# Kernel tuning notes

Hardware: AMD Instinct MI355X
Metric: run time of the kernel (lower is better)

## Reference

```python
"""Conditioned hybrid decoder trunk: 4 layers of a causal hybrid stack.

Even layers: one combined input projection feeds two parallel head groups,
  A = LongNet-style dilated sliding-window attention, mixture of (window, dilation)
      pairs (128,1), (512,4), (2048,16), merged by softmax denominators, and
  B = Griffin RG-LRU recurrent branch (width-4 causal depthwise conv, block-diagonal
      gates, gated linear recurrence) multiplied by a GeLU gate branch.
  Outputs are concatenated and mapped by one output projection.
Odd layers: one combined input projection feeds
  C = sliding-window (128) grouped-query attention with learned per-head sinks,
      computed in banded 128-query blocks, and
  D = S5-style complex-diagonal MIMO state-space layer (ZOH, associative scan) + GLU.
  Outputs are concatenated and mapped by one output projection.
Every layer: RMSNorm pre-norm + adaLN shift/scale/gate from conditioning c for both the
mixer and the gated ConvFFN channel mixer (causal depthwise conv width 3). Final RMSNorm.

Inputs:  x (BATCH, SEQ, D_MODEL) f32, c (BATCH, D_MODEL) f32, positions (BATCH, SEQ) int32,
         plus all parameters (see setup_inputs).
Output:  (BATCH, SEQ, D_MODEL).
"""
import math
import jax, jax.numpy as jnp
from jax import lax

D_MODEL = 2048
BATCH = 4
SEQ = 2048
DEPTH = 4

N_EVEN = (DEPTH + 1) // 2
N_ODD = DEPTH // 2
BLOCK = 128
ROPE_THETA = 10000.0
NORM_EPS = 1e-6

A_HEAD_DIM = 128
A_HEADS = D_MODEL // 2 // A_HEAD_DIM
A_WIDTH = A_HEADS * A_HEAD_DIM
A_PATTERNS = ((128, 1), (512, 4), (2048, 16))
B_WIDTH = D_MODEL // 2
B_BLOCKS = 8
B_BLOCK_DIM = B_WIDTH // B_BLOCKS
B_CONV = 4
LRU_C = 8.0
EVEN_IN = 3 * A_WIDTH + 2 * B_WIDTH
EVEN_MIX = A_WIDTH + B_WIDTH

C_HEAD_DIM = 64
C_HEADS = D_MODEL // 2 // C_HEAD_DIM
C_KV_HEADS = C_HEADS // 8
C_GROUP = C_HEADS // C_KV_HEADS
C_WIDTH = C_HEADS * C_HEAD_DIM
C_KV_WIDTH = C_KV_HEADS * C_HEAD_DIM
C_WINDOW = 128
D_WIDTH = D_MODEL // 2
D_GROUP_DIM = 16
D_GROUPS = D_WIDTH // D_GROUP_DIM
D_STATE = 64
ODD_IN = C_WIDTH + 2 * C_KV_WIDTH + D_WIDTH
ODD_MIX = C_WIDTH + D_WIDTH

D_FF = ((8 * D_MODEL // 3 + 127) // 128) * 128
FFN_CONV = 3


F32 = jnp.float32


def rmsnorm(x, g):
    x32 = x.astype(F32)
    y = x32 * lax.rsqrt(jnp.mean(x32 * x32, axis=-1, keepdims=True) + NORM_EPS)
    return (y * g.astype(F32)).astype(x.dtype)


def modulate(h, shift, scale):
    return (h.astype(F32) * (1.0 + scale[:, None]) + shift[:, None]).astype(h.dtype)


def rope(x, positions):
    half = x.shape[-1] // 2
    inv = ROPE_THETA ** (-jnp.arange(half, dtype=F32) / half)
    ang = positions.astype(F32)[..., None] * inv
    cos, sin = jnp.cos(ang)[:, :, None, :], jnp.sin(ang)[:, :, None, :]
    x1, x2 = x[..., :half].astype(F32), x[..., half:].astype(F32)
    return jnp.concatenate([x1 * cos - x2 * sin, x2 * cos + x1 * sin], axis=-1)


def causal_dwconv(x, w, b):
    k, s = w.shape[0], x.shape[1]
    xp = jnp.pad(x, ((0, 0), (k - 1, 0), (0, 0)))
    out = b
    for i in range(k):
        out = out + w[i] * xp[:, i:i + s]
    return out


def linear_scan(a, b):
    def combine(l, r):
        al, bl = l
        ar, br = r
        return ar * al, ar * bl + br
    _, h = lax.associative_scan(combine, (a, b), axis=1)
    return h


def banded_window_attention(q, k, v, max_dist):
    '''Causal window softmax attention in banded query blocks.
    q: (N, R, L, Dh) (R query heads share one k/v head), k, v: (N, L, Dh).
    Query t attends keys t-max_dist .. t. Returns normalised output (N, R, L, Dh)
    and log-sum-exp of the scores (N, R, L).'''
    n, r, l, dh = q.shape
    blk = min(BLOCK, l)
    nb = l // blk
    pad = -(-max_dist // blk) * blk
    span = pad + blk
    kp = jnp.pad(k.astype(F32), ((0, 0), (pad, 0), (0, 0)))
    vp = jnp.pad(v.astype(F32), ((0, 0), (pad, 0), (0, 0)))
    idx = jnp.arange(nb)[:, None] * blk + jnp.arange(span)[None, :]
    kb, vb = kp[:, idx], vp[:, idx]
    qb = q.astype(F32).reshape(n, r, nb, blk, dh)
    s = jnp.einsum('nrbqd,nbkd->nrbqk', qb, kb) * (dh ** -0.5)
    qi = jnp.arange(blk)[:, None]
    kj = jnp.arange(span)[None, :]
    dist = qi + pad - kj
    kpos = jnp.arange(nb)[:, None, None] * blk + kj[None] - pad
    valid = (dist >= 0) & (dist <= max_dist) & (kpos >= 0)
    s = jnp.where(valid, s, -jnp.inf)
    m = jnp.max(s, axis=-1, keepdims=True)
    p = jnp.exp(s - m)
    den = jnp.sum(p, axis=-1)
    o = jnp.einsum('nrbqk,nbkd->nrbqd', p, vb) / den[..., None]
    lse = m[..., 0] + jnp.log(den)
    return o.reshape(n, r, l, dh), lse.reshape(n, r, l)


def dilated_window_attention(q, k, v):
    b, s, h, dh = q.shape
    outs, lses = [], []
    for window, dil in A_PATTERNS:
        l = s // dil
        def to_sub(t):
            return t.reshape(b, l, dil, h, dh).transpose(0, 2, 3, 1, 4).reshape(b * dil * h, l, dh)
        o, lse = banded_window_attention(to_sub(q)[:, None], to_sub(k), to_sub(v), window // dil)
        outs.append(o.reshape(b, dil, h, l, dh).transpose(0, 3, 1, 2, 4).reshape(b, s, h, dh))
        lses.append(lse.reshape(b, dil, h, l).transpose(0, 3, 1, 2).reshape(b, s, h))
    w = jax.nn.softmax(jnp.stack(lses, axis=0), axis=0)
    return jnp.einsum('pbsh,pbshd->bshd', w, jnp.stack(outs, axis=0))


def rg_lru(xb, conv_w, conv_b, ga_w, ga_b, gx_w, gx_b, lam):
    b, s, _ = xb.shape
    xc = causal_dwconv(xb.astype(F32), conv_w.astype(F32), conv_b.astype(F32))
    xh = xc.reshape(b, s, B_BLOCKS, B_BLOCK_DIM)
    r = jax.nn.sigmoid(jnp.einsum('bshi,hij->bshj', xh, ga_w.astype(F32)).reshape(b, s, B_WIDTH) + ga_b.astype(F32))
    i = jax.nn.sigmoid(jnp.einsum('bshi,hij->bshj', xh, gx_w.astype(F32)).reshape(b, s, B_WIDTH) + gx_b.astype(F32))
    log_a = -LRU_C * r * jax.nn.softplus(-lam.astype(F32))
    a = jnp.exp(log_a)
    mult = jnp.sqrt(-jnp.expm1(2.0 * log_a))
    return linear_scan(a, mult * (i * xc))


def sink_window_attention(q, k, v, sinks):
    b, s, _, dh = q.shape
    qg = q.reshape(b, s, C_KV_HEADS, C_GROUP, dh).transpose(0, 2, 3, 1, 4).reshape(b * C_KV_HEADS, C_GROUP, s, dh)
    kg = k.transpose(0, 2, 1, 3).reshape(b * C_KV_HEADS, s, dh)
    vg = v.transpose(0, 2, 1, 3).reshape(b * C_KV_HEADS, s, dh)
    o, lse = banded_window_attention(qg, kg, vg, C_WINDOW - 1)
    sink = sinks.astype(F32).reshape(1, C_KV_HEADS, C_GROUP, 1)
    keep = jax.nn.sigmoid(lse.reshape(b, C_KV_HEADS, C_GROUP, s) - sink)
    o = o.reshape(b, C_KV_HEADS, C_GROUP, s, dh) * keep[..., None]
    return o.transpose(0, 3, 1, 2, 4).reshape(b, s, C_WIDTH)


def s5_ssm(u, a_re, a_im, b_re, b_im, c_re, c_im, d_skip, log_dt, glu_w, glu_b):
    b, s, _ = u.shape
    u32 = u.astype(F32).reshape(b, s, D_GROUPS, D_GROUP_DIM)
    lam = lax.complex(a_re.astype(F32), a_im.astype(F32))
    dt = jnp.exp(log_dt.astype(F32))[:, None]
    a_bar = jnp.exp(lam * dt)
    b_mat = lax.complex(b_re.astype(F32), b_im.astype(F32))
    b_bar = ((a_bar - 1.0) / lam)[..., None] * b_mat
    bu = jnp.einsum('bsgc,gpc->bsgp', u32.astype(jnp.complex64), b_bar)
    state = linear_scan(jnp.broadcast_to(a_bar, bu.shape), bu)
    c_mat = lax.complex(c_re.astype(F32), c_im.astype(F32))
    y = jnp.einsum('bsgp,gcp->bsgc', state, c_mat).real + d_skip.astype(F32).reshape(D_GROUPS, D_GROUP_DIM) * u32
    z = jax.nn.gelu(y.reshape(b, s, D_WIDTH))
    return z * jax.nn.sigmoid(z @ glu_w.astype(F32) + glu_b.astype(F32))


def even_mixer(h, positions, w_in, conv_w, conv_b, ga_w, ga_b, gx_w, gx_b, lam, w_out):
    b, s, _ = h.shape
    proj = h @ w_in
    q, k, v, xb, yb = jnp.split(proj, [A_WIDTH, 2 * A_WIDTH, 3 * A_WIDTH, 3 * A_WIDTH + B_WIDTH], axis=-1)
    q = rope(q.reshape(b, s, A_HEADS, A_HEAD_DIM), positions)
    k = rope(k.reshape(b, s, A_HEADS, A_HEAD_DIM), positions)
    attn = dilated_window_attention(q, k, v.reshape(b, s, A_HEADS, A_HEAD_DIM)).reshape(b, s, A_WIDTH)
    lru = rg_lru(xb, conv_w, conv_b, ga_w, ga_b, gx_w, gx_b, lam) * jax.nn.gelu(yb.astype(F32))
    return jnp.concatenate([attn, lru], axis=-1).astype(h.dtype) @ w_out


def odd_mixer(h, positions, w_in, sinks, a_re, a_im, b_re, b_im, c_re, c_im, d_skip, log_dt, glu_w, glu_b, w_out):
    b, s, _ = h.shape
    proj = h @ w_in
    q, k, v, u = jnp.split(proj, [C_WIDTH, C_WIDTH + C_KV_WIDTH, C_WIDTH + 2 * C_KV_WIDTH], axis=-1)
    q = rope(q.reshape(b, s, C_HEADS, C_HEAD_DIM), positions)
    k = rope(k.reshape(b, s, C_KV_HEADS, C_HEAD_DIM), positions)
    attn = sink_window_attention(q, k, v.reshape(b, s, C_KV_HEADS, C_HEAD_DIM), sinks)
    ssm = s5_ssm(u, a_re, a_im, b_re, b_im, c_re, c_im, d_skip, log_dt, glu_w, glu_b)
    return jnp.concatenate([attn, ssm], axis=-1).astype(h.dtype) @ w_out


def conv_ffn(h, w_in, conv_w, conv_b, w_out):
    u = causal_dwconv((h @ w_in).astype(F32), conv_w.astype(F32), conv_b.astype(F32))
    g, v = jnp.split(u, 2, axis=-1)
    return (jax.nn.gelu(g) * v).astype(h.dtype) @ w_out


def setup_inputs(seed: int = 0) -> dict:
    key = jax.random.key(seed)
    ks = iter(jax.random.split(key, 48))

    def nrm(shape, scale):
        return scale * jax.random.normal(next(ks), shape, F32)

    def unif(shape, lo, hi):
        return jax.random.uniform(next(ks), shape, F32, lo, hi)

    x = nrm((BATCH, SEQ, D_MODEL), 1.0)
    c = nrm((BATCH, D_MODEL), 1.0)
    positions = (jax.random.randint(next(ks), (BATCH, 1), 0, 1024, dtype=jnp.int32)
                 + jnp.arange(SEQ, dtype=jnp.int32)[None, :])
    gate_offset = jnp.repeat(jnp.array([0.0, 0.0, 1.0, 0.0, 0.0, 1.0], F32), D_MODEL)
    ada_w = nrm((DEPTH, D_MODEL, 6 * D_MODEL), 0.1 * D_MODEL ** -0.5)
    ada_b = nrm((DEPTH, 6 * D_MODEL), 0.02) + gate_offset
    norm_mix = 1.0 + nrm((DEPTH, D_MODEL), 0.05)
    norm_ffn = 1.0 + nrm((DEPTH, D_MODEL), 0.05)
    norm_final = 1.0 + nrm((D_MODEL,), 0.05)

    ev_w_in = nrm((N_EVEN, D_MODEL, EVEN_IN), D_MODEL ** -0.5)
    ev_conv_w = nrm((N_EVEN, B_CONV, B_WIDTH), B_CONV ** -0.5)
    ev_conv_b = nrm((N_EVEN, B_WIDTH), 0.02)
    ev_gate_a_w = nrm((N_EVEN, B_BLOCKS, B_BLOCK_DIM, B_BLOCK_DIM), B_BLOCK_DIM ** -0.5)
    ev_gate_a_b = nrm((N_EVEN, B_WIDTH), 0.02)
    ev_gate_x_w = nrm((N_EVEN, B_BLOCKS, B_BLOCK_DIM, B_BLOCK_DIM), B_BLOCK_DIM ** -0.5)
    ev_gate_x_b = nrm((N_EVEN, B_WIDTH), 0.02)
    a_pow_c = unif((N_EVEN, B_WIDTH), 0.9, 0.999)
    a_base = a_pow_c ** (1.0 / LRU_C)
    ev_lambda = jnp.log(a_base) - jnp.log1p(-a_base)
    ev_w_out = nrm((N_EVEN, EVEN_MIX, D_MODEL), EVEN_MIX ** -0.5)

    od_w_in = nrm((N_ODD, D_MODEL, ODD_IN), D_MODEL ** -0.5)
    od_sinks = 3.0 + nrm((N_ODD, C_HEADS), 1.0)
    od_a_re = -0.5 + nrm((N_ODD, D_GROUPS, D_STATE), 0.01)
    od_a_im = math.pi * jnp.arange(D_STATE, dtype=F32) + nrm((N_ODD, D_GROUPS, D_STATE), 0.01)
    od_b_re = nrm((N_ODD, D_GROUPS, D_STATE, D_GROUP_DIM), (2.0 * D_GROUP_DIM) ** -0.5)
    od_b_im = nrm((N_ODD, D_GROUPS, D_STATE, D_GROUP_DIM), (2.0 * D_GROUP_DIM) ** -0.5)
    od_c_re = nrm((N_ODD, D_GROUPS, D_GROUP_DIM, D_STATE), (2.0 * D_STATE) ** -0.5)
    od_c_im = nrm((N_ODD, D_GROUPS, D_GROUP_DIM, D_STATE), (2.0 * D_STATE) ** -0.5)
    od_d = nrm((N_ODD, D_WIDTH), 0.5)
    od_log_dt = unif((N_ODD, D_GROUPS), math.log(1e-3), math.log(1e-1))
    od_glu_w = nrm((N_ODD, D_WIDTH, D_WIDTH), D_WIDTH ** -0.5)
    od_glu_b = nrm((N_ODD, D_WIDTH), 0.02)
    od_w_out = nrm((N_ODD, ODD_MIX, D_MODEL), ODD_MIX ** -0.5)

    ffn_w_in = nrm((DEPTH, D_MODEL, 2 * D_FF), D_MODEL ** -0.5)
    ffn_conv_w = nrm((DEPTH, FFN_CONV, 2 * D_FF), FFN_CONV ** -0.5)
    ffn_conv_b = nrm((DEPTH, 2 * D_FF), 0.02)
    ffn_w_out = nrm((DEPTH, D_FF, D_MODEL), D_FF ** -0.5)

    return {'x': x, 'c': c, 'positions': positions,
            'ada_w': ada_w, 'ada_b': ada_b, 'norm_mix': norm_mix, 'norm_ffn': norm_ffn, 'norm_final': norm_final,
            'ev_w_in': ev_w_in, 'ev_conv_w': ev_conv_w, 'ev_conv_b': ev_conv_b,
            'ev_gate_a_w': ev_gate_a_w, 'ev_gate_a_b': ev_gate_a_b, 'ev_gate_x_w': ev_gate_x_w, 'ev_gate_x_b': ev_gate_x_b,
            'ev_lambda': ev_lambda, 'ev_w_out': ev_w_out,
            'od_w_in': od_w_in, 'od_sinks': od_sinks, 'od_a_re': od_a_re, 'od_a_im': od_a_im,
            'od_b_re': od_b_re, 'od_b_im': od_b_im, 'od_c_re': od_c_re, 'od_c_im': od_c_im,
            'od_d': od_d, 'od_log_dt': od_log_dt, 'od_glu_w': od_glu_w, 'od_glu_b': od_glu_b, 'od_w_out': od_w_out,
            'ffn_w_in': ffn_w_in, 'ffn_conv_w': ffn_conv_w, 'ffn_conv_b': ffn_conv_b, 'ffn_w_out': ffn_w_out}


def reference(x, c, positions, ada_w, ada_b, norm_mix, norm_ffn, norm_final,
              ev_w_in, ev_conv_w, ev_conv_b, ev_gate_a_w, ev_gate_a_b, ev_gate_x_w, ev_gate_x_b, ev_lambda, ev_w_out,
              od_w_in, od_sinks, od_a_re, od_a_im, od_b_re, od_b_im, od_c_re, od_c_im, od_d, od_log_dt,
              od_glu_w, od_glu_b, od_w_out,
              ffn_w_in, ffn_conv_w, ffn_conv_b, ffn_w_out):
    cond = jax.nn.silu(c.astype(F32))
    for layer in range(DEPTH):
        mod = cond @ ada_w[layer].astype(F32) + ada_b[layer].astype(F32)
        sh1, sc1, g1, sh2, sc2, g2 = jnp.split(mod, 6, axis=-1)
        h = modulate(rmsnorm(x, norm_mix[layer]), sh1, sc1)
        if layer % 2 == 0:
            e = layer // 2
            y = even_mixer(h, positions, ev_w_in[e], ev_conv_w[e], ev_conv_b[e], ev_gate_a_w[e], ev_gate_a_b[e],
                           ev_gate_x_w[e], ev_gate_x_b[e], ev_lambda[e], ev_w_out[e])
        else:
            o = layer // 2
            y = odd_mixer(h, positions, od_w_in[o], od_sinks[o], od_a_re[o], od_a_im[o], od_b_re[o], od_b_im[o],
                          od_c_re[o], od_c_im[o], od_d[o], od_log_dt[o], od_glu_w[o], od_glu_b[o], od_w_out[o])
        x = x + (g1[:, None] * y.astype(F32)).astype(x.dtype)
        h = modulate(rmsnorm(x, norm_ffn[layer]), sh2, sc2)
        f = conv_ffn(h, ffn_w_in[layer], ffn_conv_w[layer], ffn_conv_b[layer], ffn_w_out[layer])
        x = x + (g2[:, None] * f.astype(F32)).astype(x.dtype)
    return rmsnorm(x, norm_final)
```

## Files before the change

### kernel.hip

```cpp
#include <hip/hip_runtime.h>
#include <cstdio>
#include <cstdint>
namespace pg8 {
#define PG8_LAS __attribute__((address_space(3)))
typedef unsigned short bf16_t;
typedef short bf16x8 __attribute__((ext_vector_type(8)));
typedef float f32x4 __attribute__((ext_vector_type(4)));
typedef unsigned u32x4 __attribute__((ext_vector_type(4)));
typedef unsigned u32x2 __attribute__((ext_vector_type(2)));
constexpr int BM = 256, BK = 64, HALF = 128, HTB = HALF * BK * 2  , STAGE_BYTES = 8 * HTB, NXCD = 8, WGM = 8;

__host__ __device__ __forceinline__ int lds_byte(int r, int c) { const int st = (r >> 4) * 2 + (c >> 5), rr = r & 15, cc = c & 31, ob = rr * 64 + cc * 2; return st * 1024 + (ob ^ (((ob >> 9) & 1) << 5)); }
__host__ __device__ __forceinline__ void stage_rc(int b, int& R, int& C) { const int st = b / 1024, sb = b % 1024, swz = sb ^ (((sb >> 9) & 1) << 5); R = (st >> 1) * 16 + swz / 64; C = (st & 1) * 32 + (swz % 64) / 2; }
__host__ __device__ __forceinline__ int perm32(int rho) { const int n = rho >> 4, i = rho & 15; return 8 * (i >> 2) + 4 * n + (i & 3); }

struct Unit { int pm, pn; };
struct Gemm { const bf16_t* A; const bf16_t* Bt; int M, N, K; };

struct StaticOrder {
    int nM, nN, nwg, G, c;
    __host__ __device__ __forceinline__ void init(int M, int N, int G_, int c_) { nM = M / BM; nN = N / BM; nwg = nM * nN; G = G_; c = c_; }
    __host__ __device__ __forceinline__ bool next(int i, Unit& u) const {
        const long L = (long)i * G + c; if (L >= nwg) return false;
        int wgid = (int)L; { const int q = nwg / NXCD, r = nwg % NXCD, xcd = wgid % NXCD, off = wgid / NXCD; wgid = (xcd < r ? xcd * (q + 1) : r * (q + 1) + (xcd - r) * q) + off; }
        const int nig = WGM * nN, gid = wgid / nig, fm = gid * WGM, gsz = (nM - fm) < WGM ? (nM - fm) : WGM;
        u.pm = fm + ((wgid % nig) % gsz); u.pn = (wgid % nig) / gsz; return true;
    }
    __device__ __forceinline__ void a_ready(const Unit&) const {}
    __device__ __forceinline__ void done(const Unit&) const {}
};

__device__ __forceinline__ unsigned cvt_pk_bf16(float lo, float hi) { unsigned r; asm volatile("v_cvt_pk_bf16_f32 %0, %1, %2" : "=v"(r) : "v"(lo), "v"(hi)); return r; }
__device__ __forceinline__ u32x4 pack8(const f32x4 a, const f32x4 b) { u32x4 w; w.x = cvt_pk_bf16(a[0], a[1]); w.y = cvt_pk_bf16(a[2], a[3]); w.z = cvt_pk_bf16(b[0], b[1]); w.w = cvt_pk_bf16(b[2], b[3]); return w; }
__device__ __forceinline__ float bf_lo(unsigned w) { return __uint_as_float(w << 16); }
__device__ __forceinline__ float bf_hi(unsigned w) { return __uint_as_float(w & 0xffff0000u); }
__device__ __forceinline__ float gelu_tanh(float x) {
    const float u = x * (0.7978845608f + 0.0356774081f * x * x);
    const float e = __builtin_amdgcn_exp2f(-2.885390082f * u);
    return x * __builtin_amdgcn_rcpf(1.0f + e);
}
__device__ __forceinline__ f32x4 gelu4(const f32x4 v) { return (f32x4){gelu_tanh(v[0]), gelu_tanh(v[1]), gelu_tanh(v[2]), gelu_tanh(v[3])}; }
__device__ __forceinline__ float sigmoidf_fast(float x) { return __builtin_amdgcn_rcpf(1.0f + __builtin_amdgcn_exp2f(-1.4426950409f * x)); }

__device__ __forceinline__ void build_rtab(const float* ssp, int row_base, PG8_LAS float* rtab, int wr, int wc, int fr, int fq) {
    const int t = (wr * 4 + wc) * 64 + fq * 16 + fr, row = t >> 1, hf = t & 1; const float* p = ssp + (size_t)(row_base + row) * 32 + 16 * hf;
    const f32x4 p0 = *(const f32x4*)p, p1 = *(const f32x4*)(p + 4), p2 = *(const f32x4*)(p + 8), p3 = *(const f32x4*)(p + 12);
    float s = (((p0[0] + p0[1]) + (p0[2] + p0[3])) + ((p1[0] + p1[1]) + (p1[2] + p1[3]))) + (((p2[0] + p2[1]) + (p2[2] + p2[3])) + ((p3[0] + p3[1]) + (p3[2] + p3[3])));
    s += __shfl_xor(s, 1);
    if (hf == 0) rtab[row] = rsqrtf(s * (1.0f / 2048.0f) + 1e-6f);
    asm volatile("s_waitcnt lgkmcnt(0)" ::: "memory"); __builtin_amdgcn_s_barrier(); asm volatile("" ::: "memory");
}

struct EpiStore {
    static constexpr bool PERM = true, AFTER_DRAIN = false;
    bf16_t* O; int ldc;
    __device__ __forceinline__ void operator()(const f32x4 (&acc)[2][2][4][2], const Unit& u, int wr, int wc, int fr, int fq) const {
        const int row0 = u.pm * BM + wr * 64 + fr, col0 = u.pn * BM + wc * 32 + 8 * fq;
#pragma unroll
        for (int ai = 0; ai < 2; ++ai)
#pragma unroll
            for (int m = 0; m < 4; ++m) { bf16_t* rowp = O + (size_t)(row0 + ai * HALF + m * 16) * ldc + col0;
#pragma unroll
                for (int bj = 0; bj < 2; ++bj) *(u32x4*)(rowp + bj * HALF) = pack8(acc[ai][bj][m][0], acc[ai][bj][m][1]); }
    }
};

struct EpiEvenIn {
    static constexpr bool PERM = true, AFTER_DRAIN = false;
    bf16_t *Q; const float *cosT, *sinT; float qscale; const float *ss, *cv; PG8_LAS float* rtab;
    __device__ __forceinline__ void operator()(const f32x4 (&acc)[2][2][4][2], const Unit& u, int wr, int wc, int fr, int fq) const {
        const int row0 = u.pm * BM + wr * 64 + fr;
        build_rtab(ss, u.pm * BM, rtab, wr, wc, fr, fq);
        f32x4 cv4[2][2];
#pragma unroll
        for (int bj = 0; bj < 2; ++bj)
#pragma unroll
            for (int n = 0; n < 2; ++n) cv4[bj][n] = *(const f32x4*)(cv + (size_t)(u.pm >> 3) * 5120 + u.pn * BM + bj * HALF + wc * 32 + 8 * fq + 4 * n);
        if (u.pn < 8) {
            bf16_t* dst = Q + (size_t)(u.pn >> 2) * (8u << 20); const float sc = (u.pn < 4) ? qscale : 1.0f;
            const int head = (u.pn & 3) * 2 + (wc >> 1), i0 = (wc & 1) * 32 + 8 * fq;
#pragma unroll
            for (int ai = 0; ai < 2; ++ai) {
#pragma unroll
              for (int mh = 0; mh < 2; ++mh) {
                f32x4 cs[2][4];
#pragma unroll
                for (int m2 = 0; m2 < 2; ++m2) { const int m = m2; const size_t tr = (size_t)(row0 + ai * HALF + (2 * mh + m2) * 16) * 64 + i0;
                    cs[m][0] = *(const f32x4*)(cosT + tr); cs[m][1] = *(const f32x4*)(cosT + tr + 4); cs[m][2] = *(const f32x4*)(sinT + tr); cs[m][3] = *(const f32x4*)(sinT + tr + 4); }
#pragma unroll
                for (int m2 = 0; m2 < 2; ++m2) { const int m = 2 * mh + m2; const int row = row0 + ai * HALF + m * 16; const float rrm = rtab[wr * 64 + ai * HALF + m * 16 + fr];
                    const f32x4 c0 = cs[m2][0], c1 = cs[m2][1], s0 = cs[m2][2], s1 = cs[m2][3];
                    const f32x4 a0 = acc[ai][0][m][0] * rrm + cv4[0][0], a1 = acc[ai][0][m][1] * rrm + cv4[0][1], b0 = acc[ai][1][m][0] * rrm + cv4[1][0], b1 = acc[ai][1][m][1] * rrm + cv4[1][1];
                    const f32x4 o10 = (a0 * c0 - b0 * s0) * sc, o11 = (a1 * c1 - b1 * s1) * sc, o20 = (b0 * c0 + a0 * s0) * sc, o21 = (b1 * c1 + a1 * s1) * sc;
                    bf16_t* rp = dst + (size_t)row * 1024 + head * 128 + i0;
                    *(u32x4*)(rp) = pack8(o10, o11); *(u32x4*)(rp + 64) = pack8(o20, o21); } } }
        } else {
            const int sel = (u.pn - 8) >> 2; bf16_t* dst = Q + (size_t)(u.pn >> 2) * (8u << 20); const int col0 = (u.pn & 3) * 256 + wc * 32 + 8 * fq;
#pragma unroll
            for (int ai = 0; ai < 2; ++ai)
#pragma unroll
                for (int m = 0; m < 4; ++m) { bf16_t* rowp = dst + (size_t)(row0 + ai * HALF + m * 16) * 1024 + col0; const float rrm = rtab[wr * 64 + ai * HALF + m * 16 + fr];
#pragma unroll
                    for (int bj = 0; bj < 2; ++bj) { f32x4 v0 = acc[ai][bj][m][0] * rrm + cv4[bj][0], v1 = acc[ai][bj][m][1] * rrm + cv4[bj][1];
                        if (sel == 2) { v0 = gelu4(v0); v1 = gelu4(v1); }
                        *(u32x4*)(rowp + bj * HALF) = pack8(v0, v1); } }
        }
    }
};

struct EpiOddIn {
    static constexpr bool PERM = true, AFTER_DRAIN = false;
    bf16_t *Q, *K, *V, *U; const float *cosT, *sinT; float qscale; const float *ss, *cv; PG8_LAS float* rtab;
    __device__ __forceinline__ void operator()(const f32x4 (&acc)[2][2][4][2], const Unit& u, int wr, int wc, int fr, int fq) const {
        const int row0 = u.pm * BM + wr * 64 + fr;
        build_rtab(ss, u.pm * BM, rtab, wr, wc, fr, fq);
        f32x4 cv4[2][2];
#pragma unroll
        for (int bj = 0; bj < 2; ++bj)
#pragma unroll
            for (int n = 0; n < 2; ++n) cv4[bj][n] = *(const f32x4*)(cv + (size_t)(u.pm >> 3) * 2304 + u.pn * BM + bj * HALF + wc * 32 + 8 * fq + 4 * n);
        if (u.pn < 4 || (u.pn == 4 && wc < 2)) {
            const bool isq = u.pn < 4; const float sc = isq ? qscale : 1.0f;
            bf16_t* dst = isq ? Q + (u.pn * 4 + wc) * 64 : K + wc * 64; const int pitch = isq ? 1024 : 128;
#pragma unroll
            for (int ai = 0; ai < 2; ++ai) {
#pragma unroll
              for (int mh = 0; mh < 2; ++mh) {
                f32x4 cs[2][4];
#pragma unroll
                for (int m2 = 0; m2 < 2; ++m2) { const int m = m2; const size_t tr = (size_t)(row0 + ai * HALF + (2 * mh + m2) * 16) * 32 + 8 * fq;
                    cs[m][0] = *(const f32x4*)(cosT + tr); cs[m][1] = *(const f32x4*)(cosT + tr + 4); cs[m][2] = *(const f32x4*)(sinT + tr); cs[m][3] = *(const f32x4*)(sinT + tr + 4); }
#pragma unroll
                for (int m2 = 0; m2 < 2; ++m2) { const int m = 2 * mh + m2; const int row = row0 + ai * HALF + m * 16; const float rrm = rtab[wr * 64 + ai * HALF + m * 16 + fr];
                    const f32x4 c0 = cs[m2][0], c1 = cs[m2][1], s0 = cs[m2][2], s1 = cs[m2][3];
                    const f32x4 a0 = acc[ai][0][m][0] * rrm + cv4[0][0], a1 = acc[ai][0][m][1] * rrm + cv4[0][1], b0 = acc[ai][1][m][0] * rrm + cv4[1][0], b1 = acc[ai][1][m][1] * rrm + cv4[1][1];
                    const f32x4 o10 = (a0 * c0 - b0 * s0) * sc, o11 = (a1 * c1 - b1 * s1) * sc, o20 = (b0 * c0 + a0 * s0) * sc, o21 = (b1 * c1 + a1 * s1) * sc;
                    bf16_t* rp = dst + (size_t)row * pitch + 8 * fq;
                    *(u32x4*)(rp) = pack8(o10, o11); *(u32x4*)(rp + 32) = pack8(o20, o21); } } }
        } else if (u.pn == 4) {
#pragma unroll
            for (int ai = 0; ai < 2; ++ai)
#pragma unroll
                for (int m = 0; m < 4; ++m) { bf16_t* rowp = V + (size_t)(row0 + ai * HALF + m * 16) * 128 + (wc - 2) * 32 + 8 * fq; const float rrm = rtab[wr * 64 + ai * HALF + m * 16 + fr];
#pragma unroll
                    for (int bj = 0; bj < 2; ++bj) *(u32x4*)(rowp + bj * 64) = pack8(acc[ai][bj][m][0] * rrm + cv4[bj][0], acc[ai][bj][m][1] * rrm + cv4[bj][1]); }
        } else {
            const int col0 = (u.pn - 5) * 256 + wc * 32 + 8 * fq;
#pragma unroll
            for (int ai = 0; ai < 2; ++ai)
#pragma unroll
                for (int m = 0; m < 4; ++m) { bf16_t* rowp = U + ((size_t)(col0 >> 4) * 8192 + (size_t)(row0 + ai * HALF + m * 16)) * 16 + (col0 & 8); const float rrm = rtab[wr * 64 + ai * HALF + m * 16 + fr];
#pragma unroll
                    for (int bj = 0; bj < 2; ++bj) *(u32x4*)(rowp + (size_t)bj * 8 * 8192 * 16) = pack8(acc[ai][bj][m][0] * rrm + cv4[bj][0], acc[ai][bj][m][1] * rrm + cv4[bj][1]); }
        }
    }
};

struct EpiResid {
    static constexpr bool PERM = true, AFTER_DRAIN = false;
    const float* base; float* out; const float* gate; bf16_t* Hn; const float* gn; const float* scn; float* ssn;
    __device__ __forceinline__ void operator()(const f32x4 (&acc)[2][2][4][2], const Unit& u, int wr, int wc, int fr, int fq) const {
        const int row0 = u.pm * BM + wr * 64 + fr, col0 = u.pn * BM + wc * 32 + 8 * fq; const float* gp = gate + (size_t)(u.pm >> 3) * 12288 + col0;
        f32x4 gv[2][2], an[2][2];
#pragma unroll
        for (int bj = 0; bj < 2; ++bj)
#pragma unroll
            for (int n = 0; n < 2; ++n) { gv[bj][n] = *(const f32x4*)(gp + bj * HALF + n * 4);
                an[bj][n] = Hn ? *(const f32x4*)(gn + col0 + bj * HALF + n * 4) * (1.0f + *(const f32x4*)(scn + (size_t)(u.pm >> 3) * 12288 + col0 + bj * HALF + n * 4)) : (f32x4){0.f, 0.f, 0.f, 0.f}; }
#pragma unroll
        for (int ai = 0; ai < 2; ++ai) {
#pragma unroll
          for (int mh = 0; mh < 2; ++mh) {
            f32x4 bs[2][2][2];
#pragma unroll
            for (int m2 = 0; m2 < 2; ++m2) { const size_t off = (size_t)(row0 + ai * HALF + (2 * mh + m2) * 16) * 2048 + col0;
#pragma unroll
                for (int bj = 0; bj < 2; ++bj) { bs[m2][bj][0] = *(const f32x4*)(base + off + bj * HALF); bs[m2][bj][1] = *(const f32x4*)(base + off + bj * HALF + 4); } }
#pragma unroll
            for (int m2 = 0; m2 < 2; ++m2) { const int m = 2 * mh + m2; const int row = row0 + ai * HALF + m * 16; const size_t off = (size_t)row * 2048 + col0; float s2 = 0.f;
#pragma unroll
                for (int bj = 0; bj < 2; ++bj) {
                    const f32x4 o0 = bs[m2][bj][0] + gv[bj][0] * acc[ai][bj][m][0], o1 = bs[m2][bj][1] + gv[bj][1] * acc[ai][bj][m][1];
                    *(f32x4*)(out + off + bj * HALF) = o0; *(f32x4*)(out + off + bj * HALF + 4) = o1;
                    if (Hn) { s2 += ((o0[0] * o0[0] + o0[1] * o0[1]) + (o0[2] * o0[2] + o0[3] * o0[3])) + ((o1[0] * o1[0] + o1[1] * o1[1]) + (o1[2] * o1[2] + o1[3] * o1[3]));
                        *(u32x4*)(Hn + off + bj * HALF) = pack8(o0 * an[bj][0], o1 * an[bj][1]); } }
                if (Hn) { s2 += __shfl_xor(s2, 16); s2 += __shfl_xor(s2, 32); if (fq == 0) ssn[(size_t)row * 32 + u.pn * 4 + wc] = s2; }
            }
          }
        }
    }
};

struct EpiGlu {
    static constexpr bool PERM = true, AFTER_DRAIN = false;
    const bf16_t* Z; bf16_t* MIX; const float* gb;
    __device__ __forceinline__ void operator()(const f32x4 (&acc)[2][2][4][2], const Unit& u, int wr, int wc, int fr, int fq) const {
        const int row0 = u.pm * BM + wr * 64 + fr, col0 = u.pn * BM + wc * 32 + 8 * fq;
        f32x4 bv[2][2];
#pragma unroll
        for (int bj = 0; bj < 2; ++bj)
#pragma unroll
            for (int n = 0; n < 2; ++n) bv[bj][n] = *(const f32x4*)(gb + col0 + bj * HALF + 4 * n);
#pragma unroll
        for (int ai = 0; ai < 2; ++ai) {
#pragma unroll
          for (int mh = 0; mh < 2; ++mh) {
            u32x4 zq[2][2];
#pragma unroll
            for (int m2 = 0; m2 < 2; ++m2)
#pragma unroll
                for (int bj = 0; bj < 2; ++bj) zq[m2][bj] = *(const u32x4*)(Z + (size_t)(row0 + ai * HALF + (2 * mh + m2) * 16) * 1024 + col0 + bj * HALF);
#pragma unroll
            for (int m2 = 0; m2 < 2; ++m2) { const int m = 2 * mh + m2; const size_t row = (size_t)(row0 + ai * HALF + m * 16);
#pragma unroll
                for (int bj = 0; bj < 2; ++bj) { const u32x4 zr = zq[m2][bj];
                    const f32x4 v0 = acc[ai][bj][m][0] + bv[bj][0], v1 = acc[ai][bj][m][1] + bv[bj][1];
                    const f32x4 z0 = (f32x4){bf_lo(zr.x), bf_hi(zr.x), bf_lo(zr.y), bf_hi(zr.y)}, z1 = (f32x4){bf_lo(zr.z), bf_hi(zr.z), bf_lo(zr.w), bf_hi(zr.w)};
                    const f32x4 o0 = (f32x4){z0[0] * sigmoidf_fast(v0[0]), z0[1] * sigmoidf_fast(v0[1]), z0[2] * sigmoidf_fast(v0[2]), z0[3] * sigmoidf_fast(v0[3])};
                    const f32x4 o1 = (f32x4){z1[0] * sigmoidf_fast(v1[0]), z1[1] * sigmoidf_fast(v1[1]), z1[2] * sigmoidf_fast(v1[2]), z1[3] * sigmoidf_fast(v1[3])};
                    *(u32x4*)(MIX + row * 2048 + 1024 + col0 + bj * HALF) = pack8(o0, o1); } } } }
    }
};

__device__ __forceinline__ float dpp_ror1(float v) { return __builtin_bit_cast(float, __builtin_amdgcn_update_dpp(0, __builtin_bit_cast(int, v), 0x121, 0xf, 0xf, false)); }
__device__ __forceinline__ float dpp_ror2(float v) { return __builtin_bit_cast(float, __builtin_amdgcn_update_dpp(0, __builtin_bit_cast(int, v), 0x122, 0xf, 0xf, false)); }
__device__ __forceinline__ float dpp_shr1(float old, float v) { return __builtin_bit_cast(float, __builtin_amdgcn_update_dpp(__builtin_bit_cast(int, old), __builtin_bit_cast(int, v), 0x111, 0xf, 0xf, false)); }
__device__ __forceinline__ float dpp_shr2(float old, float v) { return __builtin_bit_cast(float, __builtin_amdgcn_update_dpp(__builtin_bit_cast(int, old), __builtin_bit_cast(int, v), 0x112, 0xf, 0xf, false)); }
struct EpiFfnIn {
    static constexpr bool PERM = true, AFTER_DRAIN = false;
    bf16_t* ACT; float* halo_first; float* halo_last; const float* cw; const float* cb; PG8_LAS float* exch; const float *ss, *cv;
    __device__ __forceinline__ void operator()(f32x4 (&acc)[2][2][4][2], const Unit& u, int wr, int wc, int fr, int fq) const {
        asm volatile("" : "+v"(fr), "+v"(fq));
        const int jj0 = wc * 32 + 8 * fq, jcol = u.pn * 128 + jj0;
        build_rtab(ss, u.pm * BM, exch + 1536, wr, wc, fr, fq);
        {
            f32x4 cv4[2][2];
#pragma unroll
            for (int bj = 0; bj < 2; ++bj)
#pragma unroll
                for (int n = 0; n < 2; ++n) cv4[bj][n] = *(const f32x4*)(cv + (size_t)(u.pm >> 3) * 11008 + u.pn * BM + bj * HALF + jj0 + 4 * n);
#pragma unroll
            for (int ai = 0; ai < 2; ++ai)
#pragma unroll
                for (int m = 0; m < 4; ++m) { const float r = exch[1536 + ai * HALF + wr * 64 + m * 16 + fr];
#pragma unroll
                    for (int bj = 0; bj < 2; ++bj)
#pragma unroll
                        for (int n = 0; n < 2; ++n) acc[ai][bj][m][n] = acc[ai][bj][m][n] * r + cv4[bj][n]; }
        }
        if (fr >= 14) { const int r2 = fr - 14;
#pragma unroll
            for (int bj = 0; bj < 2; ++bj)
#pragma unroll
                for (int n = 0; n < 2; ++n) {
                    *(PG8_LAS f32x4*)(exch + ((wr * 2 + r2) * 2 + bj) * 128 + jj0 + 4 * n) = acc[0][bj][3][n];
                    if (wr == 0) *(PG8_LAS f32x4*)(exch + ((2 * 2 + r2) * 2 + bj) * 128 + jj0 + 4 * n) = acc[1][bj][3][n];
                    else *(f32x4*)(halo_last + ((size_t)(u.pm * 2 + r2) * 2 + bj) * 5504 + jcol + 4 * n) = acc[1][bj][3][n];
                } }
        if (wr == 0 && fr < 2) {
#pragma unroll
            for (int bj = 0; bj < 2; ++bj)
#pragma unroll
                for (int n = 0; n < 2; ++n) *(f32x4*)(halo_first + ((size_t)(u.pm * 2 + fr) * 2 + bj) * 5504 + jcol + 4 * n) = acc[0][bj][0][n]; }
        asm volatile("s_waitcnt lgkmcnt(0)" ::: "memory"); __builtin_amdgcn_s_barrier(); asm volatile("" ::: "memory");
        const bool seq_start = (u.pm & 7) == 0;
#pragma unroll
        for (int n = 0; n < 2; ++n) {
            f32x4 w0[2], w1[2], w2[2], bb[2];
#pragma unroll
            for (int bj = 0; bj < 2; ++bj) { const int col = bj * 5504 + jcol + 4 * n;
                w0[bj] = *(const f32x4*)(cw + col); w1[bj] = *(const f32x4*)(cw + 11008 + col); w2[bj] = *(const f32x4*)(cw + 22016 + col); bb[bj] = *(const f32x4*)(cb + col); }
#pragma unroll
            for (int ai = 0; ai < 2; ++ai) {
                f32x4 prev[2];
                const int slot = 2 * ai + wr - 1;
#pragma unroll
                for (int bj = 0; bj < 2; ++bj) prev[bj] = (slot >= 0) ? *(const PG8_LAS f32x4*)(exch + ((slot * 2 + (fr & 1)) * 2 + bj) * 128 + jj0 + 4 * n) : (f32x4){0.f, 0.f, 0.f, 0.f};
#pragma unroll
                for (int m = 0; m < 4; ++m) {
                    f32x4 cv[2];
#pragma unroll
                    for (int bj = 0; bj < 2; ++bj) { const f32x4 cur = acc[ai][bj][m][n]; f32x4 o;
#pragma unroll
                        for (int q = 0; q < 4; ++q) { const float um1 = dpp_shr1(dpp_ror1(prev[bj][q]), cur[q]), um2 = dpp_shr2(dpp_ror2(prev[bj][q]), cur[q]);
                            o[q] = bb[bj][q] + w0[bj][q] * um2 + w1[bj][q] * um1 + w2[bj][q] * cur[q]; }
                        cv[bj] = o; prev[bj] = cur; }
                    const f32x4 o0 = gelu4(cv[0]) * cv[1];
                    const bool skip = (ai == 0 && m == 0) && wr == 0 && fr < 2 && !seq_start;
                    if (!skip) { u32x2 w; w.x = cvt_pk_bf16(o0[0], o0[1]); w.y = cvt_pk_bf16(o0[2], o0[3]); *(u32x2*)(ACT + (size_t)(u.pm * BM + ai * HALF + wr * 64 + m * 16 + fr) * 5504 + jcol + 4 * n) = w; }
                }
            }
        }
    }
};
template <class Epi, class Sched, bool ALIGN_EPI = false, bool SP2 = false>
__device__ __forceinline__ void gemm_phase(PG8_LAS unsigned char* lds, const Gemm g, const Sched& S, const Epi& E, int tid_in) {
    int tid = tid_in; asm volatile("" : "+v"(tid));
    const int wid = __builtin_amdgcn_readfirstlane(tid >> 6), lane = tid & 63, wr = wid >> 2, wc = wid & 3, fr = lane & 15, fq = lane >> 4;
    const int K = g.K, nt = K / BK;
    unsigned voffA[2], voffB[2];
#pragma unroll
    for (int i = 0; i < 2; ++i) { int R, C; stage_rc(tid * 16 + i * 8192, R, C); const int Rb = Epi::PERM ? ((R & ~31) + perm32(R & 31)) : R;
        voffA[i] = (unsigned)(R * K + C) * 2u; voffB[i] = (unsigned)(Rb * K + C) * 2u; }
    const size_t kstep = (size_t)(BK * 2);
    const size_t hstep = (size_t)HALF * K * 2;
    const size_t tstep = 2 * hstep;
    const unsigned ldsw = (unsigned)wid * 1024u;
    const int aoff = lds_byte(wr * 64 + fr, fq * 8), boff = lds_byte(wc * 32 + fr, fq * 8);
#define PG8_SA(b, h) (((b) * 2 + (h)) * HTB)
#define PG8_SB(b, h) ((4 + (b) * 2 + (h)) * HTB)
#define PG8_STAGE(bufoff, gbase, voff) do { _Pragma("unroll") for (int _i = 0; _i < 2; ++_i) \
        __builtin_amdgcn_global_load_lds((const unsigned*)((const char*)(gbase) + (voff)[_i]), (PG8_LAS unsigned*)(lds + (bufoff) + ldsw + _i * 8192), 16, 0, 0); } while (0)
#define PG8_LDA(dst, b, h) do { _Pragma("unroll") for (int m = 0; m < 4; ++m) _Pragma("unroll") for (int k = 0; k < 2; ++k) dst[m][k] = *(const PG8_LAS bf16x8*)(lds + PG8_SA(b, h) + aoff + m * 2048 + k * 1024); } while (0)
#define PG8_LDB(dst, b, h) do { _Pragma("unroll") for (int n = 0; n < 2; ++n) _Pragma("unroll") for (int k = 0; k < 2; ++k) dst[n][k] = *(const PG8_LAS bf16x8*)(lds + PG8_SB(b, h) + boff + n * 2048 + k * 1024); } while (0)
#define PG8_MMA(ai, bj, At, Bt) do { __builtin_amdgcn_s_setprio(1); _Pragma("unroll") for (int m = 0; m < 4; ++m) _Pragma("unroll") for (int n = 0; n < 2; ++n) _Pragma("unroll") for (int k = 0; k < 2; ++k) \
        acc[ai][bj][m][n] = __builtin_amdgcn_mfma_f32_16x16x32_bf16(Bt[n][k], At[m][k], acc[ai][bj][m][n], 0, 0, 0); __builtin_amdgcn_s_setprio(0); } while (0)
#define PG8_WAIT_V(n) asm volatile("s_waitcnt vmcnt(" #n ")" ::: "memory")
#define PG8_WAIT_L(n) asm volatile("s_waitcnt lgkmcnt(" #n ")" ::: "memory")
#define PG8_BAR __builtin_amdgcn_s_barrier()
#define PG8_SCHED __builtin_amdgcn_sched_barrier(0)
    Unit cur, nxt; int ui = 0;
    if (!S.next(0, cur)) return;
    f32x4 acc[2][2][4][2];
#pragma unroll
    for (int a = 0; a < 2; ++a)
#pragma unroll
        for (int b = 0; b < 2; ++b)
#pragma unroll
            for (int m = 0; m < 4; ++m)
#pragma unroll
                for (int n = 0; n < 2; ++n) acc[a][b][m][n] = (f32x4){0.f, 0.f, 0.f, 0.f};
    bf16x8 At[4][2], B0[2][2], B1[2][2];
    const char* cA = (const char*)g.A + (size_t)cur.pm * tstep; const char* cB = (const char*)g.Bt + (size_t)cur.pn * tstep;
    S.a_ready(cur);
    if constexpr (SP2) {
        PG8_STAGE(PG8_SB(0, 0), cB, voffB); PG8_STAGE(PG8_SB(0, 1), cB + hstep, voffB); PG8_STAGE(PG8_SA(0, 0), cA, voffA); PG8_STAGE(PG8_SA(0, 1), cA + hstep, voffA);
        if (wr == 1) PG8_BAR;
        PG8_WAIT_V(2); PG8_BAR;
        PG8_STAGE(PG8_SB(1, 0), cB + kstep, voffB); PG8_STAGE(PG8_SA(1, 0), cA + kstep, voffA); PG8_STAGE(PG8_SB(1, 1), cB + hstep + kstep, voffB);
        PG8_WAIT_V(6); PG8_BAR;
    } else {
        PG8_STAGE(PG8_SB(0, 0), cB, voffB); PG8_STAGE(PG8_SA(0, 0), cA, voffA); PG8_STAGE(PG8_SB(0, 1), cB + hstep, voffB); PG8_STAGE(PG8_SA(0, 1), cA + hstep, voffA);
        if (wr == 1) PG8_BAR;
        PG8_WAIT_V(4); PG8_BAR;
        PG8_STAGE(PG8_SB(1, 0), cB + kstep, voffB); PG8_STAGE(PG8_SA(1, 0), cA + kstep, voffA); PG8_STAGE(PG8_SB(1, 1), cB + hstep + kstep, voffB);
        PG8_WAIT_V(6); PG8_BAR;
    }
    for (;;) {
        const bool has_next = S.next(ui + 1, nxt);
        const char* nA = has_next ? (const char*)g.A + (size_t)nxt.pm * tstep : cA; const char* nB = has_next ? (const char*)g.Bt + (size_t)nxt.pn * tstep : cB;
        for (int t = 0; t < nt; t += 2) {
            const bool last = (t == nt - 2);
            const char* a1 = cA + (size_t)(t + 1) * kstep;
            const char* a2 = last ? nA : cA + (size_t)(t + 2) * kstep; const char* b2 = last ? nB : cB + (size_t)(t + 2) * kstep;
            const char* a3 = a2 + kstep; const char* b3 = b2 + kstep;
            if (last && has_next) S.a_ready(nxt);
            if constexpr (SP2) {
            PG8_LDB(B0, 0, 0); PG8_LDB(B1, 0, 1); PG8_SCHED; PG8_LDA(At, 0, 0); PG8_STAGE(PG8_SA(1, 1), a1 + hstep, voffA);
            PG8_WAIT_V(8); PG8_WAIT_L(0); PG8_BAR; PG8_MMA(0, 0, At, B0); PG8_MMA(0, 1, At, B1); PG8_BAR; PG8_SCHED;
            PG8_LDA(At, 0, 1); PG8_STAGE(PG8_SB(0, 0), b2, voffB); PG8_STAGE(PG8_SB(0, 1), b2 + hstep, voffB); PG8_STAGE(PG8_SA(0, 0), a2, voffA);
            PG8_WAIT_V(8); PG8_WAIT_L(0); PG8_BAR; PG8_MMA(1, 0, At, B0); PG8_MMA(1, 1, At, B1); PG8_BAR; PG8_SCHED;
            PG8_LDB(B0, 1, 0); PG8_LDB(B1, 1, 1); PG8_SCHED; PG8_LDA(At, 1, 0); PG8_STAGE(PG8_SA(0, 1), a2 + hstep, voffA);
            PG8_WAIT_V(8); PG8_WAIT_L(0); PG8_BAR; PG8_MMA(0, 0, At, B0); PG8_MMA(0, 1, At, B1); PG8_BAR; PG8_SCHED;
            PG8_LDA(At, 1, 1); PG8_STAGE(PG8_SB(1, 0), b3, voffB); PG8_STAGE(PG8_SB(1, 1), b3 + hstep, voffB); PG8_STAGE(PG8_SA(1, 0), a3, voffA);
            PG8_WAIT_V(8); PG8_WAIT_L(0); PG8_BAR; PG8_MMA(1, 0, At, B0); PG8_MMA(1, 1, At, B1); PG8_BAR; PG8_SCHED;
            } else {
            PG8_LDB(B0, 0, 0); PG8_SCHED; PG8_LDA(At, 0, 0); PG8_STAGE(PG8_SA(1, 1), a1 + hstep, voffA);
            PG8_WAIT_L(8); PG8_BAR; PG8_WAIT_L(0); PG8_MMA(0, 0, At, B0); PG8_BAR; PG8_SCHED;
            PG8_LDB(B1, 0, 1); PG8_STAGE(PG8_SB(0, 0), b2, voffB);
            PG8_BAR; PG8_WAIT_L(0); PG8_MMA(0, 1, At, B1); PG8_BAR;
            PG8_LDA(At, 0, 1); PG8_STAGE(PG8_SA(0, 0), a2, voffA);
            PG8_BAR; PG8_WAIT_L(0); PG8_MMA(1, 0, At, B0); PG8_BAR; PG8_SCHED;
            PG8_STAGE(PG8_SB(0, 1), b2 + hstep, voffB);
            PG8_WAIT_V(6); PG8_BAR; PG8_MMA(1, 1, At, B1); PG8_BAR;
            PG8_LDB(B0, 1, 0); PG8_SCHED; PG8_LDA(At, 1, 0); PG8_STAGE(PG8_SA(0, 1), a2 + hstep, voffA);
            PG8_WAIT_L(8); PG8_BAR; PG8_WAIT_L(0); PG8_MMA(0, 0, At, B0); PG8_BAR; PG8_SCHED;
            PG8_LDB(B1, 1, 1); PG8_STAGE(PG8_SB(1, 0), b3, voffB);
            PG8_BAR; PG8_WAIT_L(0); PG8_MMA(0, 1, At, B1); PG8_BAR;
            PG8_LDA(At, 1, 1); PG8_STAGE(PG8_SA(1, 0), a3, voffA);
            PG8_BAR; PG8_WAIT_L(0); PG8_MMA(1, 0, At, B0); PG8_BAR; PG8_SCHED;
            PG8_STAGE(PG8_SB(1, 1), b3 + hstep, voffB);
            PG8_WAIT_V(6); PG8_BAR; PG8_MMA(1, 1, At, B1); PG8_BAR;
            }
        }
        if constexpr (ALIGN_EPI) { if (wr == 0) PG8_BAR; }
        if constexpr (!Epi::AFTER_DRAIN) { E(acc, cur, wr, wc, fr, fq); S.done(cur); }
        if (!has_next) break;
#pragma unroll
        for (int a = 0; a < 2; ++a)
#pragma unroll
            for (int b = 0; b < 2; ++b)
#pragma unroll
                for (int m = 0; m < 4; ++m)
#pragma unroll
                    for (int n = 0; n < 2; ++n) acc[a][b][m][n] = (f32x4){0.f, 0.f, 0.f, 0.f};
        cur = nxt; cA = nA; cB = nB; ++ui;
        if constexpr (ALIGN_EPI) { if (wr == 1) PG8_BAR; }
    }
    PG8_WAIT_V(0);
    if constexpr (!ALIGN_EPI) { if (wr == 0) PG8_BAR; }
    PG8_BAR;
    if constexpr (Epi::AFTER_DRAIN) { E.fused(acc, cur, wr, wc, fr, fq, lds, wid, lane); S.done(cur); }
#undef PG8_SA
#undef PG8_SB
#undef PG8_STAGE
#undef PG8_LDA
#undef PG8_LDB
#undef PG8_MMA
#undef PG8_WAIT_V
#undef PG8_WAIT_L
#undef PG8_BAR
#undef PG8_SCHED
}
}

constexpr int DM = 2048, NB = 4, SEQ = 2048, MT = NB * SEQ, NLAYER = 4;
constexpr int EVEN_IN = 5120, ODD_IN = 2304, DFF = 5504, DFF2 = 11008;
constexpr float LOG2E = 1.4426950408889634f;
constexpr float QSCALE_A = 0.08838834764831845f * LOG2E;
constexpr float QSCALE_C = 0.125f * LOG2E;
enum { I_X = 0, I_C, I_POS, I_ADA_W, I_ADA_B, I_NORM_MIX, I_NORM_FFN, I_NORM_FINAL,
       I_EV_W_IN, I_EV_CONV_W, I_EV_CONV_B, I_EV_GA_W, I_EV_GA_B, I_EV_GX_W, I_EV_GX_B, I_EV_LAMBDA, I_EV_W_OUT,
       I_OD_W_IN, I_OD_SINKS, I_OD_A_RE, I_OD_A_IM, I_OD_B_RE, I_OD_B_IM, I_OD_C_RE, I_OD_C_IM, I_OD_D, I_OD_LOG_DT, I_OD_GLU_W, I_OD_GLU_B, I_OD_W_OUT,
       I_FFN_W_IN, I_FFN_CONV_W, I_FFN_CONV_B, I_FFN_W_OUT, N_INPUTS };
constexpr size_t MiB = 1u << 20;
constexpr size_t WS_CTL = 0, CTL_ZERO_BYTES = 2 * MiB;
constexpr size_t WS_SS = 516 * MiB;
constexpr size_t WS_CVEC = 524288;
constexpr int CV_EVIN = 0, CV_ODIN = 2 * 4 * 5120, CV_FFIN = CV_ODIN + 2 * 4 * 2304;
constexpr int CV_TOTAL = CV_FFIN + 4 * 4 * 11008;
constexpr size_t WS_CVPART = 526 * MiB;
constexpr size_t WS_MOD = 11 * MiB;
constexpr size_t WS_COSA = 2 * MiB, WS_SINA = 4 * MiB, WS_COSC = 6 * MiB, WS_SINC = 7 * MiB;
constexpr size_t WS_S5T = 8 * MiB;
constexpr size_t WS_WGATE = 10 * MiB;
constexpr size_t WS_W_EVIN = 12 * MiB, WS_W_EVOUT = 52 * MiB, WS_W_ODIN = 68 * MiB, WS_W_ODOUT = 86 * MiB, WS_W_GLU = 102 * MiB, WS_W_FFIN = 106 * MiB, WS_W_FFOUT = 278 * MiB;
constexpr size_t WS_H = 364 * MiB, WS_MIX = 396 * MiB, WS_Q = 428 * MiB, WS_K = 444 * MiB, WS_V = 460 * MiB, WS_XB = 476 * MiB, WS_YB = 492 * MiB;
constexpr size_t WS_XC = 508 * MiB, WS_LA = 540 * MiB, WS_LB = 572 * MiB, WS_UFF = 604 * MiB, WS_ACT = 776 * MiB, WS_END = 862 * MiB;
constexpr size_t WS_HALO_F = 508 * MiB, WS_HALO_L = 512 * MiB;
constexpr int CW_BAR = 4096;
constexpr int RING_BYTES = 131072, LDSCTL_OFF = 143360, LDS_BYTES = 147456;

#define GAS __attribute__((address_space(1)))
#define LAS __attribute__((address_space(3)))
typedef unsigned short bf16;
typedef float f32x4 __attribute__((ext_vector_type(4)));
typedef float f32x2 __attribute__((ext_vector_type(2)));
typedef unsigned u32x4 __attribute__((ext_vector_type(4)));
typedef unsigned u32x2 __attribute__((ext_vector_type(2)));
#define LDS_WAIT() asm volatile("s_waitcnt lgkmcnt(0)" ::: "memory")
using pg8::cvt_pk_bf16; using pg8::bf_lo; using pg8::bf_hi; using pg8::gelu_tanh;
__device__ __forceinline__ float wave_sum(float v) {
#pragma unroll
    for (int o = 1; o < 64; o <<= 1) v += __shfl_xor(v, o);
    return v;
}
__device__ __forceinline__ unsigned short f2bf(float f) { return (unsigned short)(cvt_pk_bf16(f, 0.f) & 0xffffu); }
__device__ __forceinline__ float bf2f(unsigned short b) { return __uint_as_float(((unsigned)b) << 16); }

struct Params { const float* in[N_INPUTS]; float* out; unsigned char* ws; int lo, hi, li, pad; };
typedef const __attribute__((address_space(4))) Params* KP;
#define KPREF(P, kp0) KP kp_ = (kp0); asm volatile("" : "+s"(kp_)); const __attribute__((address_space(4))) Params& P = *kp_
#define PHASE_IDS() int tid; asm volatile("v_mbcnt_lo_u32_b32 %0, -1, 0\n\tv_mbcnt_hi_u32_b32 %0, -1, %0" : "=v"(tid)); tid += kwave_ * 64;     const int lane = tid & 63, wave = __builtin_amdgcn_readfirstlane(tid >> 6); int bx = blockIdx.x; asm volatile("" : "+s"(bx)); const int G = gridDim.x; (void)lane; (void)wave; (void)G
#define FRESH_IDS() int ftid; asm volatile("v_mbcnt_lo_u32_b32 %0, -1, 0\n\tv_mbcnt_hi_u32_b32 %0, -1, %0" : "=v"(ftid)); const int flane = ftid, fwave = kwave; ftid += kwave * 64; int fbx = blockIdx.x; asm volatile("" : "+s"(fbx)); (void)flane; (void)fwave
#ifndef TAIL_INPROJ
#define TAIL_INPROJ 1
#endif
#define XB_TMO      128
#define XB_XCNT(j)  (256  + 64 * (j))
#define XB_XSUB(j)  (1280 + 64 * (j))
#define XB_XGEN(j)  (2304 + 64 * (j))
#define XB_TOP      3328
#define XB_TOPGEN   3392
#define XCD_BAR_WORDS 3456
#define XB_SPIN_CAP (1u << 18)
#define LAS __attribute__((address_space(3)))

__device__ __forceinline__ unsigned xb_ld(unsigned* p)              { return __hip_atomic_load(p, __ATOMIC_RELAXED, __HIP_MEMORY_SCOPE_AGENT); }
__device__ __forceinline__ unsigned xb_add(unsigned* p, unsigned v) { return __hip_atomic_fetch_add(p, v, __ATOMIC_RELAXED, __HIP_MEMORY_SCOPE_AGENT); }
__device__ __forceinline__ unsigned xb_xcc_id() { return (unsigned)__builtin_amdgcn_s_getreg((3 << 11) | 20) & 0xFu; }
#define XB_SPIN(cond, bar) do { unsigned _sp = 0; while (cond) { __builtin_amdgcn_s_sleep(1); \
    if ((++_sp & 255u) == 0u) { if (xb_ld(&(bar)[XB_TMO])) break; if (_sp > XB_SPIN_CAP) { atomicAdd(&(bar)[XB_TMO], 1u); break; } } } } while (0)

struct XcdBarrier {
    unsigned* bar; unsigned x; unsigned w0;
    volatile LAS unsigned* st;
};

__device__ __forceinline__ XcdBarrier xcd_barrier_post(unsigned* bar, volatile LAS unsigned* st) {
    XcdBarrier b; b.bar = bar; b.x = xb_xcc_id(); b.st = st;
    if (threadIdx.x == 0) (void)xb_add(&bar[XB_XCNT(b.x)], 1u);
    b.w0 = 0u;
    return b;
}
__device__ __forceinline__ void xcd_barrier_complete(unsigned* bar, unsigned x, unsigned& nloc, unsigned& nx) {
    const unsigned G = gridDim.x * gridDim.y * gridDim.z;
    unsigned sum, cnt, mine, sp = 0u;
    for (;;) {
        sum = 0u; cnt = 0u; mine = 0u;
#pragma unroll
        for (unsigned j = 0; j < 16; ++j) { const unsigned c = xb_ld(&bar[XB_XCNT(j)]); sum += c; cnt += (c > 0u) ? 1u : 0u; mine = (j == x) ? c : mine; }
        if (sum == G) break;
        __builtin_amdgcn_s_sleep(1);
        if ((++sp & 255u) == 0u) { if (xb_ld(&bar[XB_TMO])) break; if (sp > XB_SPIN_CAP) { atomicAdd(&bar[XB_TMO], 1u); break; } }
    }
    nloc = mine > 0u ? mine : 1u; nx = cnt > 0u ? cnt : 1u;
}

__device__ __forceinline__ void xcd_barrier(const XcdBarrier& b) {
    asm volatile("s_waitcnt vmcnt(0)" ::: "memory");
    __syncthreads();
    if (b.w0 != 0u && __builtin_amdgcn_mbcnt_hi(~0u, __builtin_amdgcn_mbcnt_lo(~0u, 0u)) == 0u) {
        unsigned* bar = b.bar;
        __builtin_amdgcn_s_waitcnt(0);
        unsigned nloc = b.st[0], nx = b.st[1];
        if (nloc == 0u) { xcd_barrier_complete(bar, b.x, nloc, nx); b.st[0] = nloc; b.st[1] = nx; }
        const unsigned old = xb_add(&bar[XB_XSUB(b.x)], 1u);
        const unsigned gen = old / nloc;
        if (old + 1u == (gen + 1u) * nloc) {
            __builtin_amdgcn_fence(__ATOMIC_RELEASE, "agent");
            asm volatile("s_waitcnt vmcnt(0)" ::: "memory");
            const unsigned og = xb_add(&bar[XB_TOP], 1u);
            const unsigned tg = og / nx;
            if (og + 1u == (tg + 1u) * nx) xb_add(&bar[XB_TOPGEN], 1u);
            else XB_SPIN(xb_ld(&bar[XB_TOPGEN]) == tg, bar);
            __builtin_amdgcn_fence(__ATOMIC_ACQUIRE, "agent");
            xb_add(&bar[XB_XGEN(b.x)], 1u);
            asm volatile("s_waitcnt vmcnt(0)" ::: "memory");
        } else {
            XB_SPIN(xb_ld(&bar[XB_XGEN(b.x)]) == gen, bar);
            __builtin_amdgcn_fence(__ATOMIC_ACQUIRE, "agent");
            asm volatile("s_waitcnt vmcnt(0)" ::: "memory");
        }
    }
    __syncthreads();
}
__device__ __forceinline__ void sincos_rev(double ang, float& s, float& c) {
    double rev = ang * 0.15915494309189535; rev -= floor(rev); const float fr = (float)rev;
    s = __builtin_amdgcn_sinf(fr); c = __builtin_amdgcn_cosf(fr);
}

constexpr size_t WS_S5TT = 604 * MiB, WS_S5T2 = 690 * MiB, WS_S5A32 = 707 * MiB;
__device__ __forceinline__ void s5_pre(KP kp0, LAS unsigned char* lds, int og, int tid) { KPREF(P, kp0);
    LAS float* apr = (LAS float*)lds; LAS float* api = apr + 33 * 64;
    LAS float* bbr = api + 33 * 64; LAS float* bbi = bbr + 1024;
    LAS float* cre = bbi + 1024; LAS float* cim = cre + 1024;
    LAS float* kern = cim + 1024;
    const int o = og >> 6, g = og & 63;
    const float dt = expf(P.in[I_OD_LOG_DT][og]);
    __syncthreads();
    for (int idx = tid; idx < 33 * 64; idx += 512) { const int k = idx >> 6, p = idx & 63; const float are = P.in[I_OD_A_RE][og * 64 + p], aim = P.in[I_OD_A_IM][og * 64 + p];
        const float er = expf((float)k * are * dt); float s, c; sincos_rev((double)k * (double)aim * (double)dt, s, c); apr[idx] = er * c; api[idx] = er * s; }
    for (int idx = tid; idx < 1024; idx += 512) { cre[idx] = P.in[I_OD_C_RE][(size_t)og * 1024 + idx]; cim[idx] = P.in[I_OD_C_IM][(size_t)og * 1024 + idx]; }
    __syncthreads();
    for (int idx = tid; idx < 1024; idx += 512) { const int p = idx >> 4; const float are = P.in[I_OD_A_RE][og * 64 + p], aim = P.in[I_OD_A_IM][og * 64 + p];
        const float xr = apr[64 + p] - 1.0f, xi = api[64 + p], den = 1.0f / (are * are + aim * aim), cr = (xr * are + xi * aim) * den, ci = (xi * are - xr * aim) * den;
        const float br = P.in[I_OD_B_RE][(size_t)og * 1024 + idx], bi = P.in[I_OD_B_IM][(size_t)og * 1024 + idx];
        bbr[idx] = cr * br - ci * bi; bbi[idx] = cr * bi + ci * br; }
    if (tid < 64) ((f32x2*)(P.ws + WS_S5A32))[og * 64 + tid] = (f32x2){apr[32 * 64 + tid], api[32 * 64 + tid]};
    __syncthreads();
    {
        const int pair = tid & 255, cp = pair >> 4, c = pair & 15, kh = tid >> 8; float acc[16];
#pragma unroll
        for (int kk = 0; kk < 16; ++kk) acc[kk] = 0.f;
        for (int p = 0; p < 64; ++p) { const float gr = cre[cp * 64 + p] * bbr[p * 16 + c] - cim[cp * 64 + p] * bbi[p * 16 + c], gi = cre[cp * 64 + p] * bbi[p * 16 + c] + cim[cp * 64 + p] * bbr[p * 16 + c];
#pragma unroll
            for (int kk = 0; kk < 16; ++kk) acc[kk] += gr * apr[(16 * kh + kk) * 64 + p] - gi * api[(16 * kh + kk) * 64 + p]; }
#pragma unroll
        for (int kk = 0; kk < 16; ++kk) kern[(16 * kh + kk) * 256 + pair] = acc[kk];
    }
    __syncthreads();
    bf16* TT = (bf16*)(P.ws + WS_S5TT) + (size_t)og * 512 * 640; bf16* T2 = (bf16*)(P.ws + WS_S5T2) + (size_t)og * 128 * 512;
    for (int idx = tid; idx < 512 * 64; idx += 512) { const int n = idx >> 6, ic = idx & 63, i = ic >> 1, ch = ic & 1, j = n >> 4, cp = n & 15; float v[8];
#pragma unroll
        for (int cc = 0; cc < 8; ++cc) v[cc] = (j >= i) ? kern[(j - i) * 256 + cp * 16 + 8 * ch + cc] : 0.f;
        u32x4 w; w.x = cvt_pk_bf16(v[0], v[1]); w.y = cvt_pk_bf16(v[2], v[3]); w.z = cvt_pk_bf16(v[4], v[5]); w.w = cvt_pk_bf16(v[6], v[7]);
        *(u32x4*)(TT + (size_t)n * 640 + i * 16 + 8 * ch) = w; }
    for (int idx = tid; idx < 512 * 16; idx += 512) { const int n = idx >> 4, q = idx & 15, j = n >> 4, cp = n & 15, im = q >> 3, p0 = (q & 7) * 8; float v[8];
#pragma unroll
        for (int cc = 0; cc < 8; ++cc) { const int p = p0 + cc; const float ar = apr[(j + 1) * 64 + p], ai = api[(j + 1) * 64 + p], cr = cre[cp * 64 + p], ci = cim[cp * 64 + p];
            v[cc] = im ? -(cr * ai + ci * ar) : (cr * ar - ci * ai); }
        u32x4 w; w.x = cvt_pk_bf16(v[0], v[1]); w.y = cvt_pk_bf16(v[2], v[3]); w.z = cvt_pk_bf16(v[4], v[5]); w.w = cvt_pk_bf16(v[6], v[7]);
        *(u32x4*)(TT + (size_t)n * 640 + 512 + 64 * im + p0) = w; }
    for (int idx = tid; idx < 128 * 64; idx += 512) { const int comp = idx >> 6, ic = idx & 63, i = ic >> 1, ch = ic & 1, p = comp & 63, im = comp >> 6; float v[8];
        const float ar = apr[(31 - i) * 64 + p], ai = api[(31 - i) * 64 + p];
#pragma unroll
        for (int cc = 0; cc < 8; ++cc) { const float br = bbr[p * 16 + 8 * ch + cc], bi = bbi[p * 16 + 8 * ch + cc]; v[cc] = im ? (ar * bi + ai * br) : (ar * br - ai * bi); }
        u32x4 w; w.x = cvt_pk_bf16(v[0], v[1]); w.y = cvt_pk_bf16(v[2], v[3]); w.z = cvt_pk_bf16(v[4], v[5]); w.w = cvt_pk_bf16(v[6], v[7]);
        *(u32x4*)(T2 + (size_t)comp * 512 + i * 16 + 8 * ch) = w; }
}


__device__ __forceinline__ void phase_ada(KP kp0, int kwave_, LAS unsigned char* lds) { KPREF(P, kp0); PHASE_IDS();
    LAS float* cond = (LAS float*)lds;
    LAS float* part = (LAS float*)(lds + 32768);
    const float* c = P.in[I_C];
    for (int i = tid; i < NB * DM; i += 512) { const float v = c[i]; cond[i] = v / (1.0f + __expf(-v)); }
    __syncthreads();
    float* mod = (float*)(P.ws + WS_MOD);
    for (int item = bx; item < 192; item += G) {
        const int l = item / 48, ng = item % 48;
        const float* W = P.in[I_ADA_W] + (size_t)l * DM * 12288 + (size_t)(wave * 256) * 12288 + ng * 256 + lane * 4;
        f32x4 a0 = {0.f, 0.f, 0.f, 0.f}, a1 = a0, a2 = a0, a3 = a0;
#pragma unroll 8
        for (int k = 0; k < 256; ++k) {
            const f32x4 w = *(const f32x4*)(W + (size_t)k * 12288); const int kk = wave * 256 + k;
            a0 += cond[kk] * w; a1 += cond[2048 + kk] * w; a2 += cond[4096 + kk] * w; a3 += cond[6144 + kk] * w;
        }
        LAS float* pp = part + wave * 1024 + lane * 4;
        *(LAS f32x4*)(pp) = a0; *(LAS f32x4*)(pp + 256) = a1; *(LAS f32x4*)(pp + 512) = a2; *(LAS f32x4*)(pp + 768) = a3;
        __syncthreads();
        for (int o = tid; o < 1024; o += 512) {
            float s = 0.f;
#pragma unroll
            for (int w = 0; w < 8; ++w) s += part[w * 1024 + o];
            const int b = o >> 8, cc = o & 255;
            mod[(size_t)(l * 4 + b) * 12288 + ng * 256 + cc] = s + P.in[I_ADA_B][l * 12288 + ng * 256 + cc];
        }
        __syncthreads();
    }
    if (bx >= 192 || G < 256) for (int og = (G < 256 ? bx : bx - 192); og < (G == 256 ? 64 : 128); og += (G < 256 ? G : 64)) s5_pre(kp0, lds, og, tid);
}

__device__ __forceinline__ int cmap(int type, int n) {
    if (type == 1) { if (n >= 2048) return n; const int tile = n >> 8, j = n & 255, bj = j >> 7, jj = j & 127; return tile * 256 + (jj >> 6) * 128 + bj * 64 + (jj & 63); }
    if (type == 2) {
        if (n >= 1280) return n;
        if (n < 1024) { const int tile = n >> 8, j = n & 255, bj = j >> 7, jj = j & 127; return tile * 256 + (jj >> 5) * 64 + bj * 32 + (jj & 31); }
        const int j = n - 1024, bj = j >> 7, jj = j & 127; if (jj < 64) return 1024 + (jj >> 5) * 64 + bj * 32 + (jj & 31); return 1152 + bj * 64 + (jj - 64);
    }
    if (type == 3) { const int tile = n >> 8, j = n & 255; return (j >> 7) * 5504 + tile * 128 + (j & 127); }
    return n;
}
__device__ __forceinline__ void tr_item(const float* W, int K, int N, bf16* WT, int k0, int c0a, int c0b, int dstr0, LAS float* scr, int lane, float* cv, const float* sh) {
    const int csrc = ((lane & 8) ? c0b : c0a) + (lane & 7) * 4, cl = (lane & 15) * 4;
#pragma unroll
    for (int i = 0; i < 16; ++i) { const int kk = 4 * i + (lane >> 4); const f32x4 v = __builtin_nontemporal_load((const f32x4*)(W + (size_t)(k0 + kk) * N + csrc));
        LAS float* d = scr + kk * 65 + cl; d[0] = v[0]; d[1] = v[1]; d[2] = v[2]; d[3] = v[3]; }
    LDS_WAIT(); asm volatile("" ::: "memory");
    const int c = lane & 7;
#pragma unroll
    for (int j = 0; j < 8; ++j) { const int n = (lane >> 3) + 8 * j; const LAS float* s = scr + (8 * c) * 65 + n;
        u32x4 o; o.x = cvt_pk_bf16(s[0 * 65], s[1 * 65]); o.y = cvt_pk_bf16(s[2 * 65], s[3 * 65]); o.z = cvt_pk_bf16(s[4 * 65], s[5 * 65]); o.w = cvt_pk_bf16(s[6 * 65], s[7 * 65]);
        __builtin_nontemporal_store(o, (u32x4*)(WT + (size_t)(dstr0 + n) * K + k0 + 8 * c)); }
    if (cv) { float a0 = 0.f, a1 = 0.f, a2 = 0.f, a3 = 0.f;
#pragma unroll 16
        for (int k = 0; k < 64; ++k) { const float w = scr[k * 65 + lane]; a0 += sh[k0 + k] * w; a1 += sh[12288 + k0 + k] * w; a2 += sh[2 * 12288 + k0 + k] * w; a3 += sh[3 * 12288 + k0 + k] * w; }
        cv[dstr0 + lane] = a0; cv[N + dstr0 + lane] = a1; cv[2 * N + dstr0 + lane] = a2; cv[3 * N + dstr0 + lane] = a3; }
    LDS_WAIT(); asm volatile("" ::: "memory");
}
constexpr int CONV_EVEN = 11872, CONV_ODD = 10688;
__device__ __forceinline__ int conv_total(int L) { return (L & 1) ? CONV_ODD : CONV_EVEN; }
__device__ __forceinline__ void conv_item(KP kp0, int L, int idx, LAS float* scr, int lane) { KPREF(P, kp0);
    const float* mod = (const float*)(P.ws + WS_MOD) + (size_t)L * 4 * 12288; float* cvpart = (float*)(P.ws + WS_CVPART);
    const int e = L >> 1; const bool odd = (L & 1) != 0;
    int r = idx, in_idx, K, N, ctype = 0, cvo = -1; size_t wsoff; const float* sh = mod; size_t li_off;
    const int n_in = odd ? 1152 : 2560, n_aux = odd ? 256 : 32;
    if (r < n_in) { in_idx = odd ? I_OD_W_IN : I_EV_W_IN; K = 2048; N = odd ? ODD_IN : EVEN_IN; ctype = odd ? 2 : 1; wsoff = odd ? WS_W_ODIN : WS_W_EVIN; cvo = odd ? CV_ODIN + e * 4 * ODD_IN : CV_EVIN + e * 4 * EVEN_IN; li_off = (size_t)e * K * N; }
    else if ((r -= n_in) < n_aux) {
        if (!odd) { const int mat = r >> 1, kb = r & 1, gate = mat & 1, eb = e * 8 + (mat >> 1);
#pragma unroll
            for (int nb = 0; nb < 2; ++nb)
                tr_item(P.in[gate ? I_EV_GX_W : I_EV_GA_W] + (size_t)eb * 16384, 128, 128, (bf16*)(P.ws + WS_WGATE) + ((size_t)eb * 256 + gate * 128) * 128, 64 * kb, 64 * nb, 64 * nb + 32, 64 * nb, scr, lane, nullptr, nullptr);
            return; }
        in_idx = I_OD_GLU_W; K = 1024; N = 1024; wsoff = WS_W_GLU; li_off = (size_t)e * K * N; }
    else if ((r -= n_aux) < 1024) { in_idx = odd ? I_OD_W_OUT : I_EV_W_OUT; K = 2048; N = 2048; wsoff = odd ? WS_W_ODOUT : WS_W_EVOUT; li_off = (size_t)e * K * N; }
    else if ((r -= 1024) < 5504) { in_idx = I_FFN_W_IN; K = 2048; N = DFF2; ctype = 3; wsoff = WS_W_FFIN; cvo = CV_FFIN + L * 4 * DFF2; sh = mod + 3 * DM; li_off = (size_t)L * K * N; }
    else { r -= 5504; in_idx = I_FFN_W_OUT; K = DFF; N = 2048; wsoff = WS_W_FFOUT; li_off = (size_t)L * K * N; }
    const int nblk = N / 64, kb = r / nblk, nb = r % nblk;
    tr_item(P.in[in_idx] + li_off, K, N, (bf16*)(P.ws + wsoff) + li_off, 64 * kb, cmap(ctype, 64 * nb), cmap(ctype, 64 * nb + 32), 64 * nb, scr, lane,
            cvo >= 0 ? cvpart + ((size_t)kb * CV_TOTAL + cvo) : nullptr, sh);
}
__device__ __forceinline__ void conv_range(KP kp0, LAS unsigned char* lds, int L, int first, int last, int rank, int nranks, int wave, int lane) {
    LAS float* scr = (LAS float*)(lds + wave * 16640);
    for (int it = first + rank * 8 + wave; it < last; it += nranks * 8) conv_item(kp0, L, it, scr, lane);
}
__device__ __forceinline__ void cvec_reduce(KP kp0, int L, int bx, int G, int tid) { KPREF(P, kp0);
    const float* cvpart = (const float*)(P.ws + WS_CVPART); float* cvec = (float*)(P.ws + WS_CVEC);
    const int e = L >> 1, n_in = (L & 1) ? 4 * ODD_IN : 4 * EVEN_IN, o_in = (L & 1) ? CV_ODIN + e * 4 * ODD_IN : CV_EVIN + e * 4 * EVEN_IN, o_ff = CV_FFIN + L * 4 * DFF2;
    for (int i = bx * 512 + tid; i < n_in + 4 * DFF2; i += G * 512) { const int off = i < n_in ? o_in + i : o_ff + (i - n_in); float v[32];
#pragma unroll
        for (int kb = 0; kb < 32; ++kb) v[kb] = cvpart[(size_t)kb * CV_TOTAL + off];
        float s = 0.f;
#pragma unroll
        for (int kb = 0; kb < 32; ++kb) s += v[kb];
        cvec[off] = s; }
}
__device__ __forceinline__ int conv_up(int L, bool tails) { return !tails ? conv_total(L) : (L == 0 ? CONV_EVEN : (TAIL_INPROJ ? (L == 1 ? 3776 : (L == 2 ? 1408 : 5312)) : (L == 2 ? 8064 : 6848))); }
__device__ __forceinline__ void phase_prep(KP kp0, int kwave_, LAS unsigned char* lds, bool tails) { KPREF(P, kp0); PHASE_IDS();
    {
        LAS float* scr = (LAS float*)(lds + wave * 16640);
        const int t0 = conv_up(0, tails), t1 = t0 + conv_up(1, tails), t2 = t1 + conv_up(2, tails), t3 = t2 + conv_up(3, tails);
        for (int it = bx * 8 + wave; it < t3; it += G * 8) { const int L = it < t0 ? 0 : (it < t1 ? 1 : (it < t2 ? 2 : 3)); conv_item(kp0, L, it - (L == 0 ? 0 : (L == 1 ? t0 : (L == 2 ? t1 : t2))), scr, lane); }
    }
    const int gw = bx * 8 + wave, NGW = G * 8; (void)gw; (void)NGW;
    const int gt = bx * 512 + tid, NT = G * 512;
    const int* pos = (const int*)P.in[I_POS];
    float* cosA = (float*)(P.ws + WS_COSA); float* sinA = (float*)(P.ws + WS_SINA); float* cosC = (float*)(P.ws + WS_COSC); float* sinC = (float*)(P.ws + WS_SINC);
    for (int idx = gt; idx < MT * 64; idx += NT) { const int row = idx >> 6, i = idx & 63;
        const double inv = exp2(-(double)i * (13.287712379549449 / 64.0)); float s, c; sincos_rev((double)pos[row] * inv, s, c); cosA[idx] = c; sinA[idx] = s; }
    for (int idx = gt; idx < MT * 32; idx += NT) { const int row = idx >> 5, i = idx & 31;
        const double inv = exp2(-(double)i * (13.287712379549449 / 32.0)); float s, c; sincos_rev((double)pos[row] * inv, s, c); cosC[idx] = c; sinC[idx] = s; }
    for (int idx = gt; idx < 2 * 64 * 64; idx += NT) { const int o = idx >> 12, g = (idx >> 6) & 63;
        const float are = P.in[I_OD_A_RE][idx], aim = P.in[I_OD_A_IM][idx], dt = expf(P.in[I_OD_LOG_DT][o * 64 + g]);
        const float er = expf(are * dt); float s, c; sincos_rev((double)aim * (double)dt, s, c);
        const float abr = er * c, abi = er * s, xr = abr - 1.0f, xi = abi, den = 1.0f / (are * are + aim * aim);
        const float cr = (xr * are + xi * aim) * den, ci = (xi * are - xr * aim) * den;
        f32x2* abar = (f32x2*)(P.ws + WS_S5T + (size_t)o * MiB); f32x2* bbar = (f32x2*)(P.ws + WS_S5T + (size_t)o * MiB + 65536);
        abar[idx & 4095] = (f32x2){abr, abi};
#pragma unroll
        for (int cc = 0; cc < 16; ++cc) { const float br = P.in[I_OD_B_RE][(size_t)idx * 16 + cc], bi = P.in[I_OD_B_IM][(size_t)idx * 16 + cc];
            bbar[(size_t)(idx & 4095) * 16 + cc] = (f32x2){cr * br - ci * bi, cr * bi + ci * br}; }
    }
}

__device__ __forceinline__ void phase_norm0(KP kp0, int kwave_) { KPREF(P, kp0); PHASE_IDS();
    const float* x = P.in[I_X]; const float* gwt = P.in[I_NORM_MIX];
    const float* modl = (const float*)(P.ws + WS_MOD);
    bf16* H = (bf16*)(P.ws + WS_H); float* ss = (float*)(P.ws + WS_SS);
    const int gw = bx * 8 + wave, NGW = G * 8;
    for (int row = gw; row < MT; row += NGW) {
        const f32x4* xr = (const f32x4*)(x + (size_t)row * DM) + lane;
        f32x4 v[8]; float s2 = 0.f;
#pragma unroll
        for (int j = 0; j < 8; ++j) { v[j] = xr[64 * j]; s2 += (v[j][0] * v[j][0] + v[j][1] * v[j][1]) + (v[j][2] * v[j][2] + v[j][3] * v[j][3]); }
        s2 = wave_sum(s2); if (lane < 32) ss[(size_t)row * 32 + lane] = lane == 0 ? s2 : 0.f;
        const float* sc = modl + (size_t)(row >> 11) * 12288 + DM;
        u32x2* o8 = (u32x2*)(H + (size_t)row * DM) + lane;
#pragma unroll
        for (int j = 0; j < 8; ++j) { const int col = (lane + 64 * j) * 4;
            const f32x4 y = v[j] * *(const f32x4*)(gwt + col) * (1.0f + *(const f32x4*)(sc + col));
            u32x2 w; w.x = cvt_pk_bf16(y[0], y[1]); w.y = cvt_pk_bf16(y[2], y[3]); o8[64 * j] = w; }
    }
    cvec_reduce(kp0, 0, bx, G, tid);
}
__device__ __forceinline__ void phase_final(KP kp0, int kwave_) { KPREF(P, kp0); PHASE_IDS();
    const float* gwt = P.in[I_NORM_FINAL];
    const int gw = bx * 8 + wave, NGW = G * 8;
    for (int row = gw; row < MT; row += NGW) {
        f32x4* xr = (f32x4*)(P.out + (size_t)row * DM) + lane;
        f32x4 v[8]; float ss = 0.f;
#pragma unroll
        for (int j = 0; j < 8; ++j) { v[j] = xr[64 * j]; ss += (v[j][0] * v[j][0] + v[j][1] * v[j][1]) + (v[j][2] * v[j][2] + v[j][3] * v[j][3]); }
        const float rstd = rsqrtf(wave_sum(ss) * (1.0f / DM) + 1e-6f);
#pragma unroll
        for (int j = 0; j < 8; ++j) { const int col = (lane + 64 * j) * 4; xr[64 * j] = v[j] * rstd * *(const f32x4*)(gwt + col); }
    }
}

__device__ __forceinline__ void phase_attn_a_naive(KP kp0, int kwave_) { KPREF(P, kp0); PHASE_IDS();
    const bf16* Q = (const bf16*)(P.ws + WS_Q); const bf16* K = (const bf16*)(P.ws + WS_K); const bf16* V = (const bf16*)(P.ws + WS_V); bf16* MIX = (bf16*)(P.ws + WS_MIX);
    const int gw = bx * 8 + wave, NGW = G * 8;
    for (int task = gw; task < MT * 8; task += NGW) {
        const int h = task & 7, row = task >> 3, b = row >> 11, t = row & 2047;
        const unsigned qw = *(const unsigned*)(Q + (size_t)row * 1024 + h * 128 + 2 * lane); const float q0 = bf_lo(qw), q1 = bf_hi(qw);
        float m = -INFINITY, l = 0.f, o0 = 0.f, o1 = 0.f;
        for (int pat = 0; pat < 3; ++pat) { const int dil = pat == 0 ? 1 : (pat == 1 ? 4 : 16);
            for (int j = 0; j <= 128; ++j) { const int tk = t - dil * j; if (tk < 0) break;
                const size_t kr = (size_t)(b * SEQ + tk) * 1024 + h * 128 + 2 * lane;
                const unsigned kw = *(const unsigned*)(K + kr), vw = *(const unsigned*)(V + kr);
                const float s = wave_sum(q0 * bf_lo(kw) + q1 * bf_hi(kw));
                const float mn = fmaxf(m, s), corr = exp2f(m - mn), p = exp2f(s - mn);
                l = l * corr + p; o0 = o0 * corr + p * bf_lo(vw); o1 = o1 * corr + p * bf_hi(vw); m = mn; } }
        const float inv = 1.0f / l;
        *(unsigned*)(MIX + (size_t)row * 2048 + h * 128 + 2 * lane) = cvt_pk_bf16(o0 * inv, o1 * inv);
    }
}
__device__ __forceinline__ void phase_attn_c_naive(KP kp0, int kwave_, int o_idx) { KPREF(P, kp0); PHASE_IDS();
    const bf16* Q = (const bf16*)(P.ws + WS_Q); const bf16* K = (const bf16*)(P.ws + WS_K); const bf16* V = (const bf16*)(P.ws + WS_V); bf16* MIX = (bf16*)(P.ws + WS_MIX);
    const int gw = bx * 8 + wave, NGW = G * 8;
    for (int task = gw; task < MT * 16; task += NGW) {
        const int h = task & 15, row = task >> 4, b = row >> 11, t = row & 2047, kvh = h >> 3;
        const float q = bf2f(Q[(size_t)row * 1024 + h * 64 + lane]);
        float m = -INFINITY, l = 0.f, o = 0.f;
        for (int tk = (t >= 127 ? t - 127 : 0); tk <= t; ++tk) {
            const size_t kr = (size_t)(b * SEQ + tk) * 128 + kvh * 64 + lane;
            const float s = wave_sum(q * bf2f(K[kr]));
            const float mn = fmaxf(m, s), corr = exp2f(m - mn), p = exp2f(s - mn);
            l = l * corr + p; o = o * corr + p * bf2f(V[kr]); m = mn; }
        const float sk = P.in[I_OD_SINKS][o_idx * 16 + h] * LOG2E;
        MIX[(size_t)row * 2048 + h * 64 + lane] = f2bf(o / (l + exp2f(sk - m)));
    }
}
__device__ __forceinline__ void phase_lru1_naive(KP kp0, int kwave_, int e) { KPREF(P, kp0); PHASE_IDS();
    const bf16* XB = (const bf16*)(P.ws + WS_XB); float* XC = (float*)(P.ws + WS_XC);
    const float* cw = P.in[I_EV_CONV_W] + (size_t)e * 4 * 1024; const float* cb = P.in[I_EV_CONV_B] + e * 1024;
    const int gt = bx * 512 + tid, NT = G * 512;
    for (int idx = gt; idx < MT * 1024; idx += NT) { const int row = idx >> 10, c = idx & 1023, t = row & 2047;
        float acc = cb[c];
#pragma unroll
        for (int i = 0; i < 4; ++i) { const int tt = t - 3 + i; if (tt >= 0) acc += cw[i * 1024 + c] * bf2f(XB[(size_t)(row - 3 + i) * 1024 + c]); }
        XC[idx] = acc; }
}
__device__ __forceinline__ void phase_lru2_naive(KP kp0, int kwave_, int e) { KPREF(P, kp0); PHASE_IDS();
    const float* XC = (const float*)(P.ws + WS_XC); float* LA = (float*)(P.ws + WS_LA); float* LB = (float*)(P.ws + WS_LB);
    const int gt = bx * 512 + tid, NT = G * 512;
    for (int idx = gt; idx < MT * 1024; idx += NT) { const int row = idx >> 10, c = idx & 1023, blk = c >> 7, j = c & 127;
        const float* xr = XC + (size_t)row * 1024 + blk * 128;
        const float* wa = P.in[I_EV_GA_W] + (size_t)((e * 8 + blk) * 128) * 128 + j; const float* wx = P.in[I_EV_GX_W] + (size_t)((e * 8 + blk) * 128) * 128 + j;
        float sa = P.in[I_EV_GA_B][e * 1024 + c], sx = P.in[I_EV_GX_B][e * 1024 + c];
#pragma unroll 8
        for (int i = 0; i < 128; ++i) { const float xv = xr[i]; sa += xv * wa[i * 128]; sx += xv * wx[i * 128]; }
        const float r = 1.0f / (1.0f + expf(-sa)), ig = 1.0f / (1.0f + expf(-sx));
        const float sp = log1pf(expf(-P.in[I_EV_LAMBDA][e * 1024 + c]));
        const float log_a = -8.0f * r * sp, a = expf(log_a), mult = sqrtf(-expm1f(2.0f * log_a));
        LA[idx] = a; LB[idx] = mult * ig * xr[j]; }
}
__device__ __forceinline__ void phase_lru3_naive(KP kp0, int kwave_) { KPREF(P, kp0); PHASE_IDS();
    const float* LA = (const float*)(P.ws + WS_LA); const float* LB = (const float*)(P.ws + WS_LB); const bf16* YB = (const bf16*)(P.ws + WS_YB); bf16* MIX = (bf16*)(P.ws + WS_MIX);
    if (wave != 0) return;
    for (int task = bx; task < 64; task += G) { const int b = task >> 4, c = (task & 15) * 64 + lane;
        float h = 0.f;
#pragma unroll 8
        for (int t = 0; t < SEQ; ++t) { const size_t idx = (size_t)(b * SEQ + t) * 1024 + c;
            h = LA[idx] * h + LB[idx];
            MIX[(size_t)(b * SEQ + t) * 2048 + 1024 + c] = f2bf(h * bf2f(YB[idx])); } }
}
__device__ __forceinline__ void phase_s5_naive(KP kp0, int kwave_, int o_idx) { KPREF(P, kp0); PHASE_IDS();
    const bf16* U = (const bf16*)(P.ws + WS_XB); bf16* Z = (bf16*)(P.ws + WS_YB);
    if (wave != 0) return;
    for (int bg = bx; bg < 256; bg += G) { const int b = bg >> 6, g = bg & 63;
        const f32x2 ab = ((const f32x2*)(P.ws + WS_S5T + (size_t)o_idx * MiB))[g * 64 + lane];
        const f32x2* bbp = (const f32x2*)(P.ws + WS_S5T + (size_t)o_idx * MiB + 65536) + (size_t)(g * 64 + lane) * 16;
        f32x2 bb[16]; float cre[16], cim[16], dsk[16];
#pragma unroll
        for (int c = 0; c < 16; ++c) { bb[c] = bbp[c];
            cre[c] = P.in[I_OD_C_RE][((size_t)(o_idx * 64 + g) * 16 + c) * 64 + lane]; cim[c] = P.in[I_OD_C_IM][((size_t)(o_idx * 64 + g) * 16 + c) * 64 + lane];
            dsk[c] = P.in[I_OD_D][o_idx * 1024 + g * 16 + c]; }
        float hr = 0.f, hi = 0.f;
        for (int t = 0; t < SEQ; ++t) { const size_t row = (size_t)(b * SEQ + t);
            const u32x4 u0 = *(const u32x4*)(U + row * 1024 + g * 16), u1 = *(const u32x4*)(U + row * 1024 + g * 16 + 8);
            float u[16] = {bf_lo(u0.x), bf_hi(u0.x), bf_lo(u0.y), bf_hi(u0.y), bf_lo(u0.z), bf_hi(u0.z), bf_lo(u0.w), bf_hi(u0.w),
                           bf_lo(u1.x), bf_hi(u1.x), bf_lo(u1.y), bf_hi(u1.y), bf_lo(u1.z), bf_hi(u1.z), bf_lo(u1.w), bf_hi(u1.w)};
            float bur = 0.f, bui = 0.f;
#pragma unroll
            for (int c = 0; c < 16; ++c) { bur += u[c] * bb[c][0]; bui += u[c] * bb[c][1]; }
            const float nr = ab[0] * hr - ab[1] * hi + bur, ni = ab[0] * hi + ab[1] * hr + bui; hr = nr; hi = ni;
            float zo = 0.f;
#pragma unroll
            for (int c = 0; c < 16; ++c) { const float y = wave_sum(hr * cre[c] - hi * cim[c]) + dsk[c] * u[c]; const float z = gelu_tanh(y); zo = (lane == c) ? z : zo; }
            if (lane < 16) Z[row * 1024 + g * 16 + lane] = f2bf(zo); }
    }
}
__device__ __forceinline__ void ffn_fix_panel(const float* hf, const float* hl, bf16* ACT, const float* cw, const float* cb, int pm, int tid) {
    if ((pm & 7) == 0) return;
    for (int idx = tid; idx < 2 * DFF; idx += 512) { const int j = idx % DFF, rr = idx / DFF;
        float o[2];
#pragma unroll
        for (int bj = 0; bj < 2; ++bj) { const int col = bj * DFF + j;
            const float l0 = hl[((size_t)((pm - 1) * 2 + 0) * 2 + bj) * DFF + j], l1 = hl[((size_t)((pm - 1) * 2 + 1) * 2 + bj) * DFF + j];
            const float f0 = hf[((size_t)(pm * 2 + 0) * 2 + bj) * DFF + j], f1 = hf[((size_t)(pm * 2 + 1) * 2 + bj) * DFF + j];
            const float um2 = rr == 0 ? l0 : l1, um1 = rr == 0 ? l1 : f0, u0 = rr == 0 ? f0 : f1;
            o[bj] = cb[col] + cw[col] * um2 + cw[DFF2 + col] * um1 + cw[2 * DFF2 + col] * u0; }
        ACT[(size_t)(pm * 256 + rr) * DFF + j] = f2bf(gelu_tanh(o[0]) * o[1]); }
}

typedef short s16x4 __attribute__((ext_vector_type(4)));
typedef short bf16x8v __attribute__((ext_vector_type(8)));
typedef float f32x16 __attribute__((ext_vector_type(16)));
__device__ __forceinline__ unsigned offb(unsigned row, unsigned ch) { return 256u * row + 16u * (ch ^ (((row & 3u) << 2) | ((row >> 2) & 3u))); }
constexpr int ATT_TILE_BYTES = 64 * 256, ATT_BUF_BYTES = 2 * ATT_TILE_BYTES;
__device__ __forceinline__ bf16x8v cat8(const s16x4 a, const s16x4 b) { return (bf16x8v){a[0], a[1], a[2], a[3], b[0], b[1], b[2], b[3]}; }

template <int MODE>
__device__ __forceinline__ void phase_attn(KP kp0, int kwave_, LAS unsigned char* lds, int o_idx) { KPREF(P, kp0); PHASE_IDS();
    constexpr int NKS = MODE == 0 ? 8 : 4;
    constexpr int NDT = MODE == 0 ? 4 : 2;
    constexpr int NH = 1;
    const bf16* Q = (const bf16*)(P.ws + WS_Q); const bf16* K = (const bf16*)(P.ws + WS_K); const bf16* V = (const bf16*)(P.ws + WS_V); bf16* MIX = (bf16*)(P.ws + WS_MIX);
    const int r = lane & 31, hh = lane >> 5, q4 = (lane & 15) >> 2, p4 = lane & 3, blk = (lane >> 4) & 1;
    unsigned kaddr[NKS], vaddr[2][NDT];
    { const unsigned x = ((r & 3u) << 2) | ((r >> 2) & 3u);
#pragma unroll
      for (int s = 0; s < NKS; ++s) kaddr[s] = 256u * r + 16u * (((unsigned)(2 * s + hh)) ^ x);
#pragma unroll
      for (int t = 0; t < 2; ++t)
#pragma unroll
        for (int c = 0; c < NDT; ++c) { const unsigned row = 8u * t + 4u * hh + q4, ch = 4u * c + 2u * blk + (p4 >> 1);
            vaddr[t][c] = 256u * row + 16u * (ch ^ (((row & 3u) << 2) | ((row >> 2) & 3u))) + 8u * (p4 & 1); } }
    const int nunits = MODE == 0 ? 256 : 512;
    for (int unit = bx; unit < nunits; unit += G) {
        int b, head0, q0, kt0, kt1; size_t kvbase; int kvpitch; unsigned kx = 0u;
        if (MODE == 0) { const int qb = 7 - (unit >> 5), bh = unit & 31; b = bh >> 3; head0 = bh & 7; q0 = qb * 256; kt0 = qb >= 2 ? 4 * (qb - 2) : 0; kt1 = qb * 4 + 3; kvbase = (size_t)b * SEQ * 1024 + head0 * 128; kvpitch = 1024; }
        else { b = unit >> 7; const int kvh = (unit >> 6) & 1; kx = 128u * kvh; q0 = (unit & 63) * 32; head0 = 8 * kvh + wave; kt0 = (q0 >= 127 ? q0 - 127 : 0) >> 6; kt1 = (q0 + 31) >> 6; kvbase = (size_t)b * SEQ * 128; kvpitch = 128; }
        const int tq = MODE == 0 ? q0 + 16 * (r & 15) + 2 * wave + (r >> 4) : q0 + r;
        const size_t qrow = (size_t)b * SEQ + tq;
        bf16x8v qf[NH][NKS];
#pragma unroll
        for (int hd = 0; hd < NH; ++hd)
#pragma unroll
            for (int s = 0; s < NKS; ++s) qf[hd][s] = *(const bf16x8v*)(Q + qrow * 1024 + (MODE == 0 ? head0 * 128 : (head0 + hd) * 64) + 16 * s + 8 * hh);
        f32x16 O[NH][NDT]; float m[NH], l[NH];
#pragma unroll
        for (int hd = 0; hd < NH; ++hd) { m[hd] = -1e30f; l[hd] = 0.f;
#pragma unroll
            for (int c = 0; c < NDT; ++c)
#pragma unroll
                for (int i = 0; i < 16; ++i) O[hd][c][i] = 0.f; }
        const int srow = tid >> 4, sch = tid & 15;
        const unsigned soff0 = offb(srow, sch), soff1 = offb(srow + 32, sch);
        u32x4 kreg[2], vreg[2];
        { const size_t g0 = kvbase + (size_t)(kt0 * 64 + srow) * kvpitch + sch * 8, g1 = g0 + (size_t)32 * kvpitch;
          kreg[0] = *(const u32x4*)(K + g0); kreg[1] = *(const u32x4*)(K + g1); vreg[0] = *(const u32x4*)(V + g0); vreg[1] = *(const u32x4*)(V + g1); }
        __syncthreads();
        *(LAS u32x4*)(lds + soff0) = kreg[0]; *(LAS u32x4*)(lds + soff1) = kreg[1];
        *(LAS u32x4*)(lds + ATT_TILE_BYTES + soff0) = vreg[0]; *(LAS u32x4*)(lds + ATT_TILE_BYTES + soff1) = vreg[1];
        __syncthreads();
        for (int kt = kt0; kt <= kt1; ++kt) {
            const int cur = (kt - kt0) & 1;
            LAS unsigned char* kb_ = lds + cur * ATT_BUF_BYTES; LAS unsigned char* vb_ = kb_ + ATT_TILE_BYTES;
            if (kt < kt1) { const size_t g0 = kvbase + (size_t)((kt + 1) * 64 + srow) * kvpitch + sch * 8, g1 = g0 + (size_t)32 * kvpitch;
                kreg[0] = *(const u32x4*)(K + g0); kreg[1] = *(const u32x4*)(K + g1); vreg[0] = *(const u32x4*)(V + g0); vreg[1] = *(const u32x4*)(V + g1); }
            {
                const int dq = tq - 64 * kt - 4 * hh;
#pragma unroll
                for (int hd = 0; hd < NH; ++hd) {
                    f32x16 S[2];
#pragma unroll
                    for (int kb = 0; kb < 2; ++kb) {
#pragma unroll
                        for (int i = 0; i < 16; ++i) S[kb][i] = 0.f;
#pragma unroll
                        for (int s = 0; s < NKS; ++s) { const bf16x8v kf = *(const LAS bf16x8v*)(kb_ + (kaddr[s] ^ kx) + kb * 8192); S[kb] = __builtin_amdgcn_mfma_f32_32x32x16_bf16(kf, qf[hd][s], S[kb], 0, 0, 0); }
                    }
                    float w[2][16]; float tmax = -INFINITY;
#pragma unroll
                    for (int kb = 0; kb < 2; ++kb)
#pragma unroll
                        for (int i = 0; i < 16; ++i) { const int d = dq - (kb * 32 + (i & 3) + 8 * (i >> 2));
                            if (MODE == 0) { const int cnt = (d <= 128 ? 1 : 0) + (((d & 3) == 0 && d <= 512) ? 1 : 0) + ((d & 15) == 0 ? 1 : 0); w[kb][i] = (d >= 0) ? (float)cnt : 0.f; }
                            else w[kb][i] = (d >= 0 && d <= 127) ? 1.f : 0.f;
                            S[kb][i] = (w[kb][i] > 0.f) ? S[kb][i] : -INFINITY; tmax = fmaxf(tmax, S[kb][i]); }
                    tmax = fmaxf(tmax, __shfl_xor(tmax, 32));
                    const float mn = fmaxf(m[hd], tmax), corr = __builtin_amdgcn_exp2f(m[hd] - mn); m[hd] = mn;
                    float ps = 0.f;
#pragma unroll
                    for (int kb = 0; kb < 2; ++kb)
#pragma unroll
                        for (int i = 0; i < 16; ++i) { const float pv = w[kb][i] * __builtin_amdgcn_exp2f(S[kb][i] - mn); S[kb][i] = pv; ps += pv; }
                    l[hd] = l[hd] * corr + ps;
#pragma unroll
                    for (int c = 0; c < NDT; ++c)
#pragma unroll
                        for (int i = 0; i < 16; ++i) O[hd][c][i] *= corr;
#pragma unroll
                    for (int kb = 0; kb < 2; ++kb)
#pragma unroll
                        for (int s2 = 0; s2 < 2; ++s2) {
                            bf16x8v pf; { const unsigned a0 = cvt_pk_bf16(S[kb][8 * s2 + 0], S[kb][8 * s2 + 1]), a1 = cvt_pk_bf16(S[kb][8 * s2 + 2], S[kb][8 * s2 + 3]),
                                                         a2 = cvt_pk_bf16(S[kb][8 * s2 + 4], S[kb][8 * s2 + 5]), a3 = cvt_pk_bf16(S[kb][8 * s2 + 6], S[kb][8 * s2 + 7]);
                                pf = __builtin_bit_cast(bf16x8v, (u32x4){a0, a1, a2, a3}); }
#pragma unroll
                            for (int c = 0; c < NDT; ++c) {
                                const s16x4 v0 = __builtin_amdgcn_ds_read_tr16_b64_v4i16((LAS s16x4*)(vb_ + (vaddr[0][c] ^ kx) + 256 * (32 * kb + 16 * s2)));
                                const s16x4 v1 = __builtin_amdgcn_ds_read_tr16_b64_v4i16((LAS s16x4*)(vb_ + (vaddr[1][c] ^ kx) + 256 * (32 * kb + 16 * s2)));
                                O[hd][c] = __builtin_amdgcn_mfma_f32_32x32x16_bf16(cat8(v0, v1), pf, O[hd][c], 0, 0, 0); }
                        }
                }
            }
            if (kt < kt1) { LAS unsigned char* nb_ = lds + (cur ^ 1) * ATT_BUF_BYTES;
                *(LAS u32x4*)(nb_ + soff0) = kreg[0]; *(LAS u32x4*)(nb_ + soff1) = kreg[1];
                *(LAS u32x4*)(nb_ + ATT_TILE_BYTES + soff0) = vreg[0]; *(LAS u32x4*)(nb_ + ATT_TILE_BYTES + soff1) = vreg[1]; }
            __syncthreads();
        }
        if (MODE == 0 && kt0 > 0) {
            LAS unsigned char* pk = lds + wave * 16384; LAS unsigned char* pv = pk + 8192;
            const int nfar = 4 * kt0;
            for (int s = 0; s * 16 < nfar; ++s) {
#pragma unroll
                for (int jh = 0; jh < 2; ++jh) { u32x4 kf[4], vf[4];
#pragma unroll
                    for (int j = 0; j < 4; ++j) { const int row = (lane >> 4) + 4 * (4 * jh + j), keypos = 2 * wave + (row >> 4) + 16 * (16 * s + (row & 15)); const size_t g0 = kvbase + (size_t)keypos * kvpitch + (lane & 15) * 8;
                        kf[j] = *(const u32x4*)(K + g0); vf[j] = *(const u32x4*)(V + g0); }
#pragma unroll
                    for (int j = 0; j < 4; ++j) { const unsigned so = offb((lane >> 4) + 4 * (4 * jh + j), lane & 15); *(LAS u32x4*)(pk + so) = kf[j]; *(LAS u32x4*)(pv + so) = vf[j]; } }
                f32x16 S;
#pragma unroll
                for (int i = 0; i < 16; ++i) S[i] = 0.f;
#pragma unroll
                for (int s8 = 0; s8 < NKS; ++s8) { const bf16x8v kfr = *(const LAS bf16x8v*)(pk + kaddr[s8]); S = __builtin_amdgcn_mfma_f32_32x32x16_bf16(kfr, qf[0][s8], S, 0, 0, 0); }
                float tmax = -INFINITY;
#pragma unroll
                for (int i = 0; i < 16; ++i) { const bool ok = (i >> 3) == (r >> 4); S[i] = ok ? S[i] : -INFINITY; tmax = fmaxf(tmax, S[i]); }
                tmax = fmaxf(tmax, __shfl_xor(tmax, 32));
                const float mn = fmaxf(m[0], tmax), corr = __builtin_amdgcn_exp2f(m[0] - mn); m[0] = mn;
                float ps = 0.f;
#pragma unroll
                for (int i = 0; i < 16; ++i) { const float pvv = __builtin_amdgcn_exp2f(S[i] - mn); S[i] = pvv; ps += pvv; }
                l[0] = l[0] * corr + ps;
#pragma unroll
                for (int c = 0; c < NDT; ++c)
#pragma unroll
                    for (int i = 0; i < 16; ++i) O[0][c][i] *= corr;
#pragma unroll
                for (int s2 = 0; s2 < 2; ++s2) {
                    bf16x8v pf; { const unsigned a0 = cvt_pk_bf16(S[8 * s2 + 0], S[8 * s2 + 1]), a1 = cvt_pk_bf16(S[8 * s2 + 2], S[8 * s2 + 3]), a2 = cvt_pk_bf16(S[8 * s2 + 4], S[8 * s2 + 5]), a3 = cvt_pk_bf16(S[8 * s2 + 6], S[8 * s2 + 7]);
                        pf = __builtin_bit_cast(bf16x8v, (u32x4){a0, a1, a2, a3}); }
#pragma unroll
                    for (int c = 0; c < NDT; ++c) {
                        const s16x4 v0 = __builtin_amdgcn_ds_read_tr16_b64_v4i16((LAS s16x4*)(pv + vaddr[0][c] + 256 * (16 * s2)));
                        const s16x4 v1 = __builtin_amdgcn_ds_read_tr16_b64_v4i16((LAS s16x4*)(pv + vaddr[1][c] + 256 * (16 * s2)));
                        O[0][c] = __builtin_amdgcn_mfma_f32_32x32x16_bf16(cat8(v0, v1), pf, O[0][c], 0, 0, 0); }
                }
            }
        }
#pragma unroll
        for (int hd = 0; hd < NH; ++hd) {
            float lt = l[hd] + __shfl_xor(l[hd], 32);
            if (MODE == 1) lt += __builtin_amdgcn_exp2f(P.in[I_OD_SINKS][o_idx * 16 + head0 + hd] * LOG2E - m[hd]);
            const float inv = 1.0f / lt;
            bf16* orow = MIX + qrow * 2048 + (MODE == 0 ? head0 * 128 : (head0 + hd) * 64);
#pragma unroll
            for (int c = 0; c < NDT; ++c)
#pragma unroll
                for (int g4 = 0; g4 < 4; ++g4) { u32x2 o; o.x = cvt_pk_bf16(O[hd][c][4 * g4 + 0] * inv, O[hd][c][4 * g4 + 1] * inv); o.y = cvt_pk_bf16(O[hd][c][4 * g4 + 2] * inv, O[hd][c][4 * g4 + 3] * inv);
                    *(u32x2*)(orow + 32 * c + 8 * g4 + 4 * hh) = o; }
        }
    }
    __syncthreads();
}
__device__ __forceinline__ void phase_s5(KP kp0, int kwave_, LAS unsigned char* lds, int o_idx) { KPREF(P, kp0); PHASE_IDS();
    const bf16* Ug = (const bf16*)(P.ws + WS_XB); bf16* Z = (bf16*)(P.ws + WS_YB);
    constexpr int UP = 1296;
    LAS unsigned char* uc = lds; LAS float* eL = (LAS float*)(lds + 64 * UP);
    const int r = lane & 31, hh = lane >> 5;
    for (int bg = bx; bg < 256; bg += G) { const int b = bg >> 6, g = bg & 63, og = o_idx * 64 + g;
        const bf16* TT = (const bf16*)(P.ws + WS_S5TT) + (size_t)og * 512 * 640; const bf16* T2 = (const bf16*)(P.ws + WS_S5T2) + (size_t)og * 128 * 512;
        __syncthreads();
        { const int row = tid >> 3, piece = tid & 7; const bf16* src = Ug + ((size_t)g * MT + (size_t)b * SEQ + 32 * row) * 16 + piece * 64;
#pragma unroll
          for (int q = 0; q < 8; ++q) *(LAS u32x4*)(uc + row * UP + (piece * 8 + q) * 16) = *(const u32x4*)(src + q * 8); }
        __syncthreads();
        {
            const int rt = wave & 1, ct = wave >> 1; f32x16 acc;
#pragma unroll
            for (int i = 0; i < 16; ++i) acc[i] = 0.f;
            const bf16* bp = T2 + (size_t)(32 * ct + r) * 512 + 8 * hh;
#pragma unroll 8
            for (int s = 0; s < 32; ++s) { const bf16x8v bf = *(const bf16x8v*)(bp + 16 * s); const bf16x8v af = *(const LAS bf16x8v*)(uc + (32 * rt + r) * UP + 32 * s + 16 * hh);
                acc = __builtin_amdgcn_mfma_f32_32x32x16_bf16(af, bf, acc, 0, 0, 0); }
#pragma unroll
            for (int i = 0; i < 16; ++i) eL[(32 * rt + (i & 3) + 8 * (i >> 2) + 4 * hh) * 128 + 32 * ct + r] = acc[i];
        }
        __syncthreads();
        if (wave == 0) { const f32x2 a32 = ((const f32x2*)(P.ws + WS_S5A32))[og * 64 + lane]; float hr = 0.f, hi = 0.f;
            for (int ch = 0; ch < 64; ++ch) { *(LAS unsigned short*)(uc + ch * UP + 1024 + lane * 2) = f2bf(hr); *(LAS unsigned short*)(uc + ch * UP + 1152 + lane * 2) = f2bf(hi);
                const float er = eL[ch * 128 + lane], ei = eL[ch * 128 + 64 + lane]; const float nr = a32[0] * hr - a32[1] * hi + er, ni = a32[0] * hi + a32[1] * hr + ei; hr = nr; hi = ni; } }
        __syncthreads();
        const float dsk = P.in[I_OD_D][o_idx * 1024 + g * 16 + (r & 15)];
#pragma unroll
        for (int cti = 0; cti < 2; ++cti) { const int ct = wave + 8 * cti; f32x16 acc0, acc1;
#pragma unroll
            for (int i = 0; i < 16; ++i) { acc0[i] = 0.f; acc1[i] = 0.f; }
            const bf16* bp = TT + (size_t)(32 * ct + r) * 640 + 8 * hh;
#pragma unroll 8
            for (int s = 0; s < 40; ++s) { const bf16x8v bf = *(const bf16x8v*)(bp + 16 * s);
                const bf16x8v a0 = *(const LAS bf16x8v*)(uc + r * UP + 32 * s + 16 * hh), a1 = *(const LAS bf16x8v*)(uc + (32 + r) * UP + 32 * s + 16 * hh);
                acc0 = __builtin_amdgcn_mfma_f32_32x32x16_bf16(a0, bf, acc0, 0, 0, 0); acc1 = __builtin_amdgcn_mfma_f32_32x32x16_bf16(a1, bf, acc1, 0, 0, 0); }
            const int n = 32 * ct + r, j = n >> 4, cp = n & 15;
#pragma unroll
            for (int rt = 0; rt < 2; ++rt)
#pragma unroll
                for (int i = 0; i < 16; ++i) { const int ch = 32 * rt + (i & 3) + 8 * (i >> 2) + 4 * hh; const float y = (rt ? acc1[i] : acc0[i]) + dsk * bf2f(*(const LAS unsigned short*)(uc + ch * UP + n * 2));
                    Z[((size_t)b * SEQ + 32 * ch + j) * 1024 + g * 16 + cp] = f2bf(gelu_tanh(y)); }
        }
    }
}

__device__ __forceinline__ void phase_lru(KP kp0, int kwave_, LAS unsigned char* lds, int e) { KPREF(P, kp0); PHASE_IDS();
    const bf16* XB = (const bf16*)(P.ws + WS_XB); const bf16* YB = (const bf16*)(P.ws + WS_YB); bf16* MIX = (bf16*)(P.ws + WS_MIX);
    LAS unsigned char* xcL = lds;
    LAS float* aL = (LAS float*)(lds + 69632); LAS float* bL = (LAS float*)(lds + 86016);
    LAS float* sA = (LAS float*)(lds + 102400); LAS float* sB = (LAS float*)(lds + 104448);
    LAS float* carry = (LAS float*)(lds + 106496);
    const int c16 = lane & 15, kq = lane >> 4, cg = tid & 15, rg = tid >> 4;
    for (int item = bx; item < 256; item += G) { const int b = item >> 6, blk = (item >> 3) & 7, oct = item & 7, ch0 = blk * 128 + oct * 16;
        float cw[4][8], cb[8];
#pragma unroll
        for (int q = 0; q < 8; ++q) { cb[q] = P.in[I_EV_CONV_B][e * 1024 + blk * 128 + cg * 8 + q];
#pragma unroll
            for (int i = 0; i < 4; ++i) cw[i][q] = P.in[I_EV_CONV_W][(size_t)(e * 4 + i) * 1024 + blk * 128 + cg * 8 + q]; }
        bf16x8v bfr[4], bfi[4];
        { const bf16* wg = (const bf16*)(P.ws + WS_WGATE) + ((size_t)(e * 8 + blk) * 256 + oct * 16 + c16) * 128 + 8 * kq;
#pragma unroll
          for (int s = 0; s < 4; ++s) { bfr[s] = *(const bf16x8v*)(wg + 32 * s); bfi[s] = *(const bf16x8v*)(wg + 128 * 128 + 32 * s); } }
        const float gab = P.in[I_EV_GA_B][e * 1024 + ch0 + c16], gxb = P.in[I_EV_GX_B][e * 1024 + ch0 + c16];
        const float sp8 = -8.0f * log1pf(expf(-P.in[I_EV_LAMBDA][e * 1024 + ch0 + c16]));
        if (tid < 16) carry[tid] = 0.f;
        for (int tc = 0; tc < 8; ++tc) { const int t0 = tc * 256;
            __syncthreads();
            {
                u32x4 xin[11];
#pragma unroll
                for (int i = 0; i < 11; ++i) { const int tt = t0 + 8 * rg - 3 + i;
                    xin[i] = (tt >= 0) ? *(const u32x4*)(XB + (size_t)(b * SEQ + tt) * 1024 + blk * 128 + cg * 8) : (u32x4){0u, 0u, 0u, 0u}; }
#pragma unroll
                for (int j = 0; j < 8; ++j) { float o[8];
#pragma unroll
                    for (int q = 0; q < 8; ++q) o[q] = cb[q];
#pragma unroll
                    for (int i = 0; i < 4; ++i) { const u32x4 x = xin[j + i];
                        o[0] += cw[i][0] * bf_lo(x.x); o[1] += cw[i][1] * bf_hi(x.x); o[2] += cw[i][2] * bf_lo(x.y); o[3] += cw[i][3] * bf_hi(x.y);
                        o[4] += cw[i][4] * bf_lo(x.z); o[5] += cw[i][5] * bf_hi(x.z); o[6] += cw[i][6] * bf_lo(x.w); o[7] += cw[i][7] * bf_hi(x.w); }
                    u32x4 w; w.x = cvt_pk_bf16(o[0], o[1]); w.y = cvt_pk_bf16(o[2], o[3]); w.z = cvt_pk_bf16(o[4], o[5]); w.w = cvt_pk_bf16(o[6], o[7]);
                    *(LAS u32x4*)(xcL + (8 * rg + j) * 272 + cg * 16) = w; }
            }
            __syncthreads();
#pragma unroll
            for (int rb = 0; rb < 2; ++rb) { const int row0 = 32 * wave + 16 * rb;
                f32x4 accr = {0.f, 0.f, 0.f, 0.f}, acci = {0.f, 0.f, 0.f, 0.f};
#pragma unroll
                for (int s = 0; s < 4; ++s) { const bf16x8v af = *(const LAS bf16x8v*)(xcL + (row0 + c16) * 272 + 64 * s + 16 * kq);
                    accr = __builtin_amdgcn_mfma_f32_16x16x32_bf16(af, bfr[s], accr, 0, 0, 0); acci = __builtin_amdgcn_mfma_f32_16x16x32_bf16(af, bfi[s], acci, 0, 0, 0); }
#pragma unroll
                for (int i = 0; i < 4; ++i) { const int row = row0 + 4 * kq + i;
                    const float rr = 1.0f / (1.0f + __expf(-(accr[i] + gab))), ig = 1.0f / (1.0f + __expf(-(acci[i] + gxb)));
                    const float a = __expf(sp8 * rr), mult = sqrtf(fmaxf(1.0f - a * a, 0.f));
                    const float xv = bf2f(*(const LAS unsigned short*)(xcL + row * 272 + (oct * 16 + c16) * 2));
                    aL[row * 16 + c16] = a; bL[row * 16 + c16] = mult * ig * xv; }
            }
            __syncthreads();
            float av[8], bv[8], A = 1.f, B = 0.f;
#pragma unroll
            for (int i = 0; i < 8; ++i) { av[i] = aL[(8 * rg + i) * 16 + cg]; bv[i] = bL[(8 * rg + i) * 16 + cg]; B = av[i] * B + bv[i]; A *= av[i]; }
            sA[rg * 16 + cg] = A; sB[rg * 16 + cg] = B;
            __syncthreads();
            float h = carry[cg];
            for (int j = 0; j < rg; ++j) h = sA[j * 16 + cg] * h + sB[j * 16 + cg];
#pragma unroll
            for (int i = 0; i < 8; ++i) { h = av[i] * h + bv[i]; const size_t row = (size_t)(b * SEQ + t0 + 8 * rg + i);
                MIX[row * 2048 + 1024 + ch0 + cg] = f2bf(h * bf2f(YB[row * 1024 + ch0 + cg])); }
            __syncthreads();
            if (rg == 31) carry[cg] = h;
        }
    }
}

constexpr int N_PHASES = 2 + 11 * NLAYER + 1;
#ifndef NREP_G
#define NREP_G 1
#endif
#ifndef NREP_M
#define NREP_M 1
#endif
#ifndef NREP_MB
#define NREP_MB 1
#endif
#ifndef NREP_BAR
#define NREP_BAR 1
#endif
#ifndef NREP_E
#define NREP_E 1
#endif
#ifndef NREP_P
#define NREP_P 1
#endif
#ifndef TAIL_INPROJ
#define TAIL_INPROJ 1
#endif
#ifndef MK_ONE_LAUNCH
#define MK_ONE_LAUNCH 1
#endif
__global__ void __launch_bounds__(512, 2) fwd(Params P) {
    extern __shared__ __attribute__((aligned(16))) unsigned char lds_raw[];
    LAS unsigned char* lds = (LAS unsigned char*)lds_raw;
    const int kwave = __builtin_amdgcn_readfirstlane((int)threadIdx.x >> 6);
    for (int u = threadIdx.x; u < (LDS_BYTES - LDSCTL_OFF) / 4; u += 512) ((LAS unsigned*)(lds + LDSCTL_OFF))[u] = 0u;
    __syncthreads();
    const KP kp = (KP)__builtin_amdgcn_kernarg_segment_ptr();
    const int ph_lo = kp->lo, ph_hi = kp->hi;
    unsigned* barw = (unsigned*)(kp->ws + WS_CTL) + CW_BAR + kp->li * XCD_BAR_WORDS;
    XcdBarrier bar; bar.bar = barw; bar.x = 0; bar.w0 = 0u; bar.st = nullptr;
    if (ph_hi - ph_lo > 1) bar = xcd_barrier_post(barw, (volatile LAS unsigned*)(lds + LDSCTL_OFF + 64));
    bar.w0 = (kwave == 0) ? 1u : 0u;
    const bool tails = gridDim.x == 256;
#define RUN(p) (ph_lo <= (p) && (p) < ph_hi)
#define SEAM(p) do { if (RUN(p) && RUN((p) + 1)) for (int rb_ = 0; rb_ < NREP_BAR; ++rb_) xcd_barrier(bar); } while (0)

    if (RUN(0)) for (int rep = 0; rep < NREP_P; ++rep) phase_ada(kp, kwave, lds);
    SEAM(0);
    if (RUN(1)) for (int rep = 0; rep < NREP_P; ++rep) phase_prep(kp, kwave, lds, tails);
    SEAM(1);
    for (int l = 0; l < NLAYER; ++l) {
        const int pb = 2 + 11 * l, e = l >> 1; const bool odd = (l & 1) != 0;
        if (RUN(pb + 0) && l == 0) for (int rep = 0; rep < NREP_E; ++rep) phase_norm0(kp, kwave);
        if (l == 0) SEAM(pb + 0);
        if (RUN(pb + 1)) for (int rep = 0; rep < NREP_G; ++rep) { KPREF(P, kp); const int kwave_ = kwave; PHASE_IDS(); const bf16* H = (const bf16*)(P.ws + WS_H); bf16* Qb = (bf16*)(P.ws + WS_Q);
            if (!odd) { pg8::Gemm g{H, (const bf16*)(P.ws + WS_W_EVIN) + (size_t)e * EVEN_IN * DM, MT, EVEN_IN, DM}; pg8::StaticOrder S; S.init(MT, EVEN_IN, G, bx);
                pg8::EpiEvenIn E{Qb, (const float*)(P.ws + WS_COSA), (const float*)(P.ws + WS_SINA), QSCALE_A, (const float*)(P.ws + WS_SS) + (size_t)(2 * l) * MT * 32, (const float*)(P.ws + WS_CVEC) + CV_EVIN + (size_t)e * 4 * EVEN_IN, (LAS float*)(lds + RING_BYTES + 6144)};
                pg8::gemm_phase<pg8::EpiEvenIn, pg8::StaticOrder, true, true>(lds, g, S, E, tid);
                { FRESH_IDS();
                if (tails && rep + 1 == NREP_G && fbx >= 128) {
                    if (l == 0) { if (TAIL_INPROJ) conv_range(kp, lds, 1, 3776, 6848, fbx - 128, 128, fwave, flane); }
                    else if (fbx < 192) s5_pre(kp, lds, 64 + fbx - 128, ftid);
                    else if (TAIL_INPROJ) conv_range(kp, lds, 3, 5312, 6848, fbx - 192, 64, fwave, flane); } } }
            else { pg8::Gemm g{H, (const bf16*)(P.ws + WS_W_ODIN) + (size_t)e * ODD_IN * DM, MT, ODD_IN, DM}; pg8::StaticOrder S; S.init(MT, ODD_IN, G, bx);
                pg8::EpiOddIn E{Qb, (bf16*)(P.ws + WS_K), (bf16*)(P.ws + WS_V), (bf16*)(P.ws + WS_XB), (const float*)(P.ws + WS_COSC), (const float*)(P.ws + WS_SINC), QSCALE_C, (const float*)(P.ws + WS_SS) + (size_t)(2 * l) * MT * 32, (const float*)(P.ws + WS_CVEC) + CV_ODIN + (size_t)e * 4 * ODD_IN, (LAS float*)(lds + RING_BYTES + 6144)};
                pg8::gemm_phase<pg8::EpiOddIn, pg8::StaticOrder, true, true>(lds, g, S, E, tid);
                { FRESH_IDS(); if (TAIL_INPROJ && tails && rep + 1 == NREP_G && l == 1 && fbx >= 32) conv_range(kp, lds, 2, 1408, 6784, fbx - 32, 224, fwave, flane); } }
        }
        SEAM(pb + 1);
        if (RUN(pb + 2)) for (int rep = 0; rep < NREP_M; ++rep) { if (!odd) phase_attn<0>(kp, kwave, lds, 0); else phase_attn<1>(kp, kwave, lds, e); }
        if (RUN(pb + 3)) for (int rep = 0; rep < (odd ? NREP_MB : 1); ++rep) { if (!odd) phase_lru(kp, kwave, lds, e); else phase_s5(kp, kwave, lds, e); }
        SEAM(pb + 3);
        if (RUN(pb + 4)) {
            if (odd) for (int rep = 0; rep < NREP_G; ++rep) { KPREF(P, kp); const int kwave_ = kwave; PHASE_IDS(); const bf16* YBb = (const bf16*)(P.ws + WS_YB); bf16* MIX = (bf16*)(P.ws + WS_MIX); pg8::Gemm g{YBb, (const bf16*)(P.ws + WS_W_GLU) + (size_t)e * 1024 * 1024, MT, 1024, 1024}; pg8::StaticOrder S; S.init(MT, 1024, G, bx);
                pg8::EpiGlu E{YBb, MIX, P.in[I_OD_GLU_B] + e * 1024};
                pg8::gemm_phase<pg8::EpiGlu, pg8::StaticOrder, true, true>(lds, g, S, E, tid);
                { FRESH_IDS(); if (TAIL_INPROJ && tails && rep + 1 == NREP_G && l == 1 && fbx >= 128) conv_range(kp, lds, 2, 6784, 8064, fbx - 128, 128, fwave, flane); } }
        }
        if (odd) SEAM(pb + 4);
        if (RUN(pb + 6)) for (int rep = 0; rep < NREP_G; ++rep) { KPREF(P, kp); const int kwave_ = kwave; PHASE_IDS(); const bf16* MIX = (const bf16*)(P.ws + WS_MIX); const float* mod = (const float*)(P.ws + WS_MOD);
            const bf16* W = odd ? (const bf16*)(P.ws + WS_W_ODOUT) + (size_t)e * DM * DM : (const bf16*)(P.ws + WS_W_EVOUT) + (size_t)e * DM * DM;
            pg8::Gemm g{MIX, W, MT, DM, DM}; pg8::StaticOrder S; S.init(MT, DM, G, bx);
            pg8::EpiResid E{l == 0 ? P.in[I_X] : P.out, rep + 1 < NREP_G ? (float*)(P.ws + 710 * MiB) : P.out, mod + (size_t)l * 4 * 12288 + 2 * DM, rep + 1 < NREP_G ? nullptr : (bf16*)(P.ws + WS_H), P.in[I_NORM_FFN] + l * DM, mod + (size_t)l * 4 * 12288 + 4 * DM, (float*)(P.ws + WS_SS) + (size_t)(2 * l + 1) * MT * 32};
            pg8::gemm_phase<pg8::EpiResid, pg8::StaticOrder, true, true>(lds, g, S, E, tid);
        }
        SEAM(pb + 6);
        if (RUN(pb + 8)) for (int rep = 0; rep < NREP_G; ++rep) { KPREF(P, kp); const int kwave_ = kwave; PHASE_IDS(); const bf16* H = (const bf16*)(P.ws + WS_H);
            pg8::Gemm g{H, (const bf16*)(P.ws + WS_W_FFIN) + (size_t)l * DFF2 * DM, MT, DFF2, DM}; pg8::StaticOrder S; S.init(MT, DFF2, G, bx);
            pg8::EpiFfnIn E{(bf16*)(P.ws + WS_ACT), (float*)(P.ws + WS_HALO_F), (float*)(P.ws + WS_HALO_L), P.in[I_FFN_CONV_W] + (size_t)l * 3 * DFF2, P.in[I_FFN_CONV_B] + (size_t)l * DFF2, (LAS float*)(lds + RING_BYTES), (const float*)(P.ws + WS_SS) + (size_t)(2 * l + 1) * MT * 32, (const float*)(P.ws + WS_CVEC) + CV_FFIN + (size_t)l * 4 * DFF2};
            pg8::gemm_phase<pg8::EpiFfnIn, pg8::StaticOrder, true, true>(lds, g, S, E, tid);
            { FRESH_IDS(); if (tails && rep + 1 == NREP_G && l + 1 < NLAYER && fbx >= 96) conv_range(kp, lds, l + 1, l == 1 ? 8064 : 6848, conv_total(l + 1), fbx - 96, 160, fwave, flane); }
        }
        SEAM(pb + 8);
        if (RUN(pb + 10)) for (int rep = 0; rep < NREP_G; ++rep) { KPREF(P, kp); const int kwave_ = kwave; PHASE_IDS(); const bf16* ACT = (const bf16*)(P.ws + WS_ACT); const float* mod = (const float*)(P.ws + WS_MOD);
            pg8::Gemm g{ACT, (const bf16*)(P.ws + WS_W_FFOUT) + (size_t)l * DM * DFF, MT, DM, DFF}; pg8::StaticOrder S; S.init(MT, DM, G, bx);
            if (l + 1 < NLAYER && rep == 0) cvec_reduce(kp, l + 1, bx, G, tid);
            { pg8::Unit fu; int lastpm = -1; for (int i = 0; S.next(i, fu); ++i) if (fu.pm != lastpm) { lastpm = fu.pm;
                ffn_fix_panel((const float*)(P.ws + WS_HALO_F), (const float*)(P.ws + WS_HALO_L), (bf16*)(P.ws + WS_ACT), P.in[I_FFN_CONV_W] + (size_t)l * 3 * DFF2, P.in[I_FFN_CONV_B] + (size_t)l * DFF2, fu.pm, tid); }
              asm volatile("s_waitcnt vmcnt(0)" ::: "memory"); __syncthreads(); }
            pg8::EpiResid E{P.out, rep + 1 < NREP_G ? (float*)(P.ws + 710 * MiB) : P.out, mod + (size_t)l * 4 * 12288 + 5 * DM, (rep + 1 < NREP_G || l == NLAYER - 1) ? nullptr : (bf16*)(P.ws + WS_H), P.in[I_NORM_MIX] + (l + 1 < NLAYER ? l + 1 : l) * DM, mod + (size_t)(l + 1 < NLAYER ? l + 1 : l) * 4 * 12288 + DM, (float*)(P.ws + WS_SS) + (size_t)(2 * l + 2) * MT * 32};
            pg8::gemm_phase<pg8::EpiResid, pg8::StaticOrder, true, true>(lds, g, S, E, tid);
        }
        SEAM(pb + 10);
    }
    if (RUN(N_PHASES - 1)) phase_final(kp, kwave);
#undef RUN
#undef SEAM
}

extern "C" void kernel_launch(void* const* d_in, const int* in_sizes, int n_in, void* d_out, int out_size, void* d_ws, size_t ws_size, hipStream_t stream) {
    static int grid = 0;
    if (grid == 0) {
        if (n_in != N_INPUTS || out_size != MT * DM || ws_size < WS_END) { fprintf(stderr, "kernel_launch: unexpected shapes: n_in %d out %d ws %zu (need %zu)\n", n_in, out_size, ws_size, (size_t)WS_END); grid = -1; return; }
        int dev = 0, cus = 0, per_cu = 0;
        if (hipGetDevice(&dev) != hipSuccess || hipDeviceGetAttribute(&cus, hipDeviceAttributeMultiprocessorCount, dev) != hipSuccess) { grid = -1; return; }
        if (hipFuncSetAttribute((const void*)fwd, hipFuncAttributeMaxDynamicSharedMemorySize, LDS_BYTES) != hipSuccess) { fprintf(stderr, "kernel_launch: hipFuncSetAttribute failed\n"); grid = -1; return; }
        if (hipOccupancyMaxActiveBlocksPerMultiprocessor(&per_cu, (const void*)fwd, 512, LDS_BYTES) != hipSuccess || per_cu < 1) fprintf(stderr, "kernel_launch: occupancy query says %d\n", per_cu);
        (void)hipGetLastError();
        grid = cus;
    }
    if (grid < 0) return;
    if (hipMemsetAsync((char*)d_ws + WS_CTL, 0, CTL_ZERO_BYTES, stream) != hipSuccess) return;
    Params p{};
    for (int i = 0; i < N_INPUTS; ++i) p.in[i] = (const float*)d_in[i];
    p.out = (float*)d_out; p.ws = (unsigned char*)d_ws; p.pad = 0;
#if MK_ONE_LAUNCH
    p.lo = 0; p.hi = N_PHASES; p.li = 0;
    hipLaunchKernelGGL(fwd, dim3(grid), dim3(512), LDS_BYTES, stream, p);
#else
    for (int ph = 0; ph < N_PHASES; ++ph) { p.lo = ph; p.hi = ph + 1; p.li = 0; hipLaunchKernelGGL(fwd, dim3(grid), dim3(512), LDS_BYTES, stream, p); }
#endif
    const hipError_t le = hipPeekAtLastError();
    if (le != hipSuccess) fprintf(stderr, "kernel_launch: launch failed: %s\n", hipGetErrorName(le));
}
```

Measured before the change: 3.950 ms.

## Store residual stream in bf16 and pipeline loads in S5 and RG-LRU phases

The residual-add epilogues now read and write the residual stream as bf16 in a workspace buffer, instead of f32 in the output. The final layer still writes f32 to the output. This halves residual traffic in the output-projection and FFN-out GEMM epilogues, at the cost of bf16 rounding accumulating in the residual across layers. Separately, the S5 MFMA stages preload B operands into registers with double buffering, and the S5 output is staged through LDS so global writes are coalesced. The RG-LRU phase prefetches the next chunk's conv inputs and gate values, and replaces its serial cross-row-group carry with a shuffle-based wave scan and double-buffered carry; unused naive phases and the S5 table setup loop are removed.

```diff
diff --git a/kernel.hip b/kernel.hip
--- a/kernel.hip
+++ b/kernel.hip
@@ -158,7 +158,7 @@
 
 struct EpiResid {
     static constexpr bool PERM = true, AFTER_DRAIN = false;
-    const float* base; float* out; const float* gate; bf16_t* Hn; const float* gn; const float* scn; float* ssn;
+    const float* base32; const bf16_t* baseb; bf16_t* outb; float* out32; const float* gate; bf16_t* Hn; const float* gn; const float* scn; float* ssn;
     __device__ __forceinline__ void operator()(const f32x4 (&acc)[2][2][4][2], const Unit& u, int wr, int wc, int fr, int fq) const {
         const int row0 = u.pm * BM + wr * 64 + fr, col0 = u.pn * BM + wc * 32 + 8 * fq; const float* gp = gate + (size_t)(u.pm >> 3) * 12288 + col0;
         f32x4 gv[2][2], an[2][2];
@@ -175,13 +175,16 @@
 #pragma unroll
             for (int m2 = 0; m2 < 2; ++m2) { const size_t off = (size_t)(row0 + ai * HALF + (2 * mh + m2) * 16) * 2048 + col0;
 #pragma unroll
-                for (int bj = 0; bj < 2; ++bj) { bs[m2][bj][0] = *(const f32x4*)(base + off + bj * HALF); bs[m2][bj][1] = *(const f32x4*)(base + off + bj * HALF + 4); } }
+                for (int bj = 0; bj < 2; ++bj) {
+                    if (base32) { bs[m2][bj][0] = *(const f32x4*)(base32 + off + bj * HALF); bs[m2][bj][1] = *(const f32x4*)(base32 + off + bj * HALF + 4); }
+                    else { const u32x4 w = *(const u32x4*)(baseb + off + bj * HALF); bs[m2][bj][0] = (f32x4){bf_lo(w.x), bf_hi(w.x), bf_lo(w.y), bf_hi(w.y)}; bs[m2][bj][1] = (f32x4){bf_lo(w.z), bf_hi(w.z), bf_lo(w.w), bf_hi(w.w)}; } } }
 #pragma unroll
             for (int m2 = 0; m2 < 2; ++m2) { const int m = 2 * mh + m2; const int row = row0 + ai * HALF + m * 16; const size_t off = (size_t)row * 2048 + col0; float s2 = 0.f;
 #pragma unroll
                 for (int bj = 0; bj < 2; ++bj) {
                     const f32x4 o0 = bs[m2][bj][0] + gv[bj][0] * acc[ai][bj][m][0], o1 = bs[m2][bj][1] + gv[bj][1] * acc[ai][bj][m][1];
-                    *(f32x4*)(out + off + bj * HALF) = o0; *(f32x4*)(out + off + bj * HALF + 4) = o1;
+                    if (out32) { *(f32x4*)(out32 + off + bj * HALF) = o0; *(f32x4*)(out32 + off + bj * HALF + 4) = o1; }
+                    else *(u32x4*)(outb + off + bj * HALF) = pack8(o0, o1);
                     if (Hn) { s2 += ((o0[0] * o0[0] + o0[1] * o0[1]) + (o0[2] * o0[2] + o0[3] * o0[3])) + ((o1[0] * o1[0] + o1[1] * o1[1]) + (o1[2] * o1[2] + o1[3] * o1[3]));
                         *(u32x4*)(Hn + off + bj * HALF) = pack8(o0 * an[bj][0], o1 * an[bj][1]); } }
                 if (Hn) { s2 += __shfl_xor(s2, 16); s2 += __shfl_xor(s2, 32); if (fq == 0) ssn[(size_t)row * 32 + u.pn * 4 + wc] = s2; }
@@ -438,6 +441,7 @@
 constexpr size_t WS_H = 364 * MiB, WS_MIX = 396 * MiB, WS_Q = 428 * MiB, WS_K = 444 * MiB, WS_V = 460 * MiB, WS_XB = 476 * MiB, WS_YB = 492 * MiB;
 constexpr size_t WS_XC = 508 * MiB, WS_LA = 540 * MiB, WS_LB = 572 * MiB, WS_UFF = 604 * MiB, WS_ACT = 776 * MiB, WS_END = 862 * MiB;
 constexpr size_t WS_HALO_F = 508 * MiB, WS_HALO_L = 512 * MiB;
+constexpr size_t WS_XRES = 712 * MiB;
 constexpr int CW_BAR = 4096;
 constexpr int RING_BYTES = 131072, LDSCTL_OFF = 143360, LDS_BYTES = 147456;
 
@@ -701,17 +705,6 @@
         const double inv = exp2(-(double)i * (13.287712379549449 / 64.0)); float s, c; sincos_rev((double)pos[row] * inv, s, c); cosA[idx] = c; sinA[idx] = s; }
     for (int idx = gt; idx < MT * 32; idx += NT) { const int row = idx >> 5, i = idx & 31;
         const double inv = exp2(-(double)i * (13.287712379549449 / 32.0)); float s, c; sincos_rev((double)pos[row] * inv, s, c); cosC[idx] = c; sinC[idx] = s; }
-    for (int idx = gt; idx < 2 * 64 * 64; idx += NT) { const int o = idx >> 12, g = (idx >> 6) & 63;
-        const float are = P.in[I_OD_A_RE][idx], aim = P.in[I_OD_A_IM][idx], dt = expf(P.in[I_OD_LOG_DT][o * 64 + g]);
-        const float er = expf(are * dt); float s, c; sincos_rev((double)aim * (double)dt, s, c);
-        const float abr = er * c, abi = er * s, xr = abr - 1.0f, xi = abi, den = 1.0f / (are * are + aim * aim);
-        const float cr = (xr * are + xi * aim) * den, ci = (xi * are - xr * aim) * den;
-        f32x2* abar = (f32x2*)(P.ws + WS_S5T + (size_t)o * MiB); f32x2* bbar = (f32x2*)(P.ws + WS_S5T + (size_t)o * MiB + 65536);
-        abar[idx & 4095] = (f32x2){abr, abi};
-#pragma unroll
-        for (int cc = 0; cc < 16; ++cc) { const float br = P.in[I_OD_B_RE][(size_t)idx * 16 + cc], bi = P.in[I_OD_B_IM][(size_t)idx * 16 + cc];
-            bbar[(size_t)(idx & 4095) * 16 + cc] = (f32x2){cr * br - ci * bi, cr * bi + ci * br}; }
-    }
 }
 
 __device__ __forceinline__ void phase_norm0(KP kp0, int kwave_) { KPREF(P, kp0); PHASE_IDS();
@@ -748,100 +741,6 @@
     }
 }
 
-__device__ __forceinline__ void phase_attn_a_naive(KP kp0, int kwave_) { KPREF(P, kp0); PHASE_IDS();
-    const bf16* Q = (const bf16*)(P.ws + WS_Q); const bf16* K = (const bf16*)(P.ws + WS_K); const bf16* V = (const bf16*)(P.ws + WS_V); bf16* MIX = (bf16*)(P.ws + WS_MIX);
-    const int gw = bx * 8 + wave, NGW = G * 8;
-    for (int task = gw; task < MT * 8; task += NGW) {
-        const int h = task & 7, row = task >> 3, b = row >> 11, t = row & 2047;
-        const unsigned qw = *(const unsigned*)(Q + (size_t)row * 1024 + h * 128 + 2 * lane); const float q0 = bf_lo(qw), q1 = bf_hi(qw);
-        float m = -INFINITY, l = 0.f, o0 = 0.f, o1 = 0.f;
-        for (int pat = 0; pat < 3; ++pat) { const int dil = pat == 0 ? 1 : (pat == 1 ? 4 : 16);
-            for (int j = 0; j <= 128; ++j) { const int tk = t - dil * j; if (tk < 0) break;
-                const size_t kr = (size_t)(b * SEQ + tk) * 1024 + h * 128 + 2 * lane;
-                const unsigned kw = *(const unsigned*)(K + kr), vw = *(const unsigned*)(V + kr);
-                const float s = wave_sum(q0 * bf_lo(kw) + q1 * bf_hi(kw));
-                const float mn = fmaxf(m, s), corr = exp2f(m - mn), p = exp2f(s - mn);
-                l = l * corr + p; o0 = o0 * corr + p * bf_lo(vw); o1 = o1 * corr + p * bf_hi(vw); m = mn; } }
-        const float inv = 1.0f / l;
-        *(unsigned*)(MIX + (size_t)row * 2048 + h * 128 + 2 * lane) = cvt_pk_bf16(o0 * inv, o1 * inv);
-    }
-}
-__device__ __forceinline__ void phase_attn_c_naive(KP kp0, int kwave_, int o_idx) { KPREF(P, kp0); PHASE_IDS();
-    const bf16* Q = (const bf16*)(P.ws + WS_Q); const bf16* K = (const bf16*)(P.ws + WS_K); const bf16* V = (const bf16*)(P.ws + WS_V); bf16* MIX = (bf16*)(P.ws + WS_MIX);
-    const int gw = bx * 8 + wave, NGW = G * 8;
-    for (int task = gw; task < MT * 16; task += NGW) {
-        const int h = task & 15, row = task >> 4, b = row >> 11, t = row & 2047, kvh = h >> 3;
-        const float q = bf2f(Q[(size_t)row * 1024 + h * 64 + lane]);
-        float m = -INFINITY, l = 0.f, o = 0.f;
-        for (int tk = (t >= 127 ? t - 127 : 0); tk <= t; ++tk) {
-            const size_t kr = (size_t)(b * SEQ + tk) * 128 + kvh * 64 + lane;
-            const float s = wave_sum(q * bf2f(K[kr]));
-            const float mn = fmaxf(m, s), corr = exp2f(m - mn), p = exp2f(s - mn);
-            l = l * corr + p; o = o * corr + p * bf2f(V[kr]); m = mn; }
-        const float sk = P.in[I_OD_SINKS][o_idx * 16 + h] * LOG2E;
-        MIX[(size_t)row * 2048 + h * 64 + lane] = f2bf(o / (l + exp2f(sk - m)));
-    }
-}
-__device__ __forceinline__ void phase_lru1_naive(KP kp0, int kwave_, int e) { KPREF(P, kp0); PHASE_IDS();
-    const bf16* XB = (const bf16*)(P.ws + WS_XB); float* XC = (float*)(P.ws + WS_XC);
-    const float* cw = P.in[I_EV_CONV_W] + (size_t)e * 4 * 1024; const float* cb = P.in[I_EV_CONV_B] + e * 1024;
-    const int gt = bx * 512 + tid, NT = G * 512;
-    for (int idx = gt; idx < MT * 1024; idx += NT) { const int row = idx >> 10, c = idx & 1023, t = row & 2047;
-        float acc = cb[c];
-#pragma unroll
-        for (int i = 0; i < 4; ++i) { const int tt = t - 3 + i; if (tt >= 0) acc += cw[i * 1024 + c] * bf2f(XB[(size_t)(row - 3 + i) * 1024 + c]); }
-        XC[idx] = acc; }
-}
-__device__ __forceinline__ void phase_lru2_naive(KP kp0, int kwave_, int e) { KPREF(P, kp0); PHASE_IDS();
-    const float* XC = (const float*)(P.ws + WS_XC); float* LA = (float*)(P.ws + WS_LA); float* LB = (float*)(P.ws + WS_LB);
-    const int gt = bx * 512 + tid, NT = G * 512;
-    for (int idx = gt; idx < MT * 1024; idx += NT) { const int row = idx >> 10, c = idx & 1023, blk = c >> 7, j = c & 127;
-        const float* xr = XC + (size_t)row * 1024 + blk * 128;
-        const float* wa = P.in[I_EV_GA_W] + (size_t)((e * 8 + blk) * 128) * 128 + j; const float* wx = P.in[I_EV_GX_W] + (size_t)((e * 8 + blk) * 128) * 128 + j;
-        float sa = P.in[I_EV_GA_B][e * 1024 + c], sx = P.in[I_EV_GX_B][e * 1024 + c];
-#pragma unroll 8
-        for (int i = 0; i < 128; ++i) { const float xv = xr[i]; sa += xv * wa[i * 128]; sx += xv * wx[i * 128]; }
-        const float r = 1.0f / (1.0f + expf(-sa)), ig = 1.0f / (1.0f + expf(-sx));
-        const float sp = log1pf(expf(-P.in[I_EV_LAMBDA][e * 1024 + c]));
-        const float log_a = -8.0f * r * sp, a = expf(log_a), mult = sqrtf(-expm1f(2.0f * log_a));
-        LA[idx] = a; LB[idx] = mult * ig * xr[j]; }
-}
-__device__ __forceinline__ void phase_lru3_naive(KP kp0, int kwave_) { KPREF(P, kp0); PHASE_IDS();
-    const float* LA = (const float*)(P.ws + WS_LA); const float* LB = (const float*)(P.ws + WS_LB); const bf16* YB = (const bf16*)(P.ws + WS_YB); bf16* MIX = (bf16*)(P.ws + WS_MIX);
-    if (wave != 0) return;
-    for (int task = bx; task < 64; task += G) { const int b = task >> 4, c = (task & 15) * 64 + lane;
-        float h = 0.f;
-#pragma unroll 8
-        for (int t = 0; t < SEQ; ++t) { const size_t idx = (size_t)(b * SEQ + t) * 1024 + c;
-            h = LA[idx] * h + LB[idx];
-            MIX[(size_t)(b * SEQ + t) * 2048 + 1024 + c] = f2bf(h * bf2f(YB[idx])); } }
-}
-__device__ __forceinline__ void phase_s5_naive(KP kp0, int kwave_, int o_idx) { KPREF(P, kp0); PHASE_IDS();
-    const bf16* U = (const bf16*)(P.ws + WS_XB); bf16* Z = (bf16*)(P.ws + WS_YB);
-    if (wave != 0) return;
-    for (int bg = bx; bg < 256; bg += G) { const int b = bg >> 6, g = bg & 63;
-        const f32x2 ab = ((const f32x2*)(P.ws + WS_S5T + (size_t)o_idx * MiB))[g * 64 + lane];
-        const f32x2* bbp = (const f32x2*)(P.ws + WS_S5T + (size_t)o_idx * MiB + 65536) + (size_t)(g * 64 + lane) * 16;
-        f32x2 bb[16]; float cre[16], cim[16], dsk[16];
-#pragma unroll
-        for (int c = 0; c < 16; ++c) { bb[c] = bbp[c];
-            cre[c] = P.in[I_OD_C_RE][((size_t)(o_idx * 64 + g) * 16 + c) * 64 + lane]; cim[c] = P.in[I_OD_C_IM][((size_t)(o_idx * 64 + g) * 16 + c) * 64 + lane];
-            dsk[c] = P.in[I_OD_D][o_idx * 1024 + g * 16 + c]; }
-        float hr = 0.f, hi = 0.f;
-        for (int t = 0; t < SEQ; ++t) { const size_t row = (size_t)(b * SEQ + t);
-            const u32x4 u0 = *(const u32x4*)(U + row * 1024 + g * 16), u1 = *(const u32x4*)(U + row * 1024 + g * 16 + 8);
-            float u[16] = {bf_lo(u0.x), bf_hi(u0.x), bf_lo(u0.y), bf_hi(u0.y), bf_lo(u0.z), bf_hi(u0.z), bf_lo(u0.w), bf_hi(u0.w),
-                           bf_lo(u1.x), bf_hi(u1.x), bf_lo(u1.y), bf_hi(u1.y), bf_lo(u1.z), bf_hi(u1.z), bf_lo(u1.w), bf_hi(u1.w)};
-            float bur = 0.f, bui = 0.f;
-#pragma unroll
-            for (int c = 0; c < 16; ++c) { bur += u[c] * bb[c][0]; bui += u[c] * bb[c][1]; }
-            const float nr = ab[0] * hr - ab[1] * hi + bur, ni = ab[0] * hi + ab[1] * hr + bui; hr = nr; hi = ni;
-            float zo = 0.f;
-#pragma unroll
-            for (int c = 0; c < 16; ++c) { const float y = wave_sum(hr * cre[c] - hi * cim[c]) + dsk[c] * u[c]; const float z = gelu_tanh(y); zo = (lane == c) ? z : zo; }
-            if (lane < 16) Z[row * 1024 + g * 16 + lane] = f2bf(zo); }
-    }
-}
 __device__ __forceinline__ void ffn_fix_panel(const float* hf, const float* hl, bf16* ACT, const float* cw, const float* cb, int pm, int tid) {
     if ((pm & 7) == 0) return;
     for (int idx = tid; idx < 2 * DFF; idx += 512) { const int j = idx % DFF, rr = idx / DFF;
@@ -1036,9 +935,13 @@
 #pragma unroll
             for (int i = 0; i < 16; ++i) acc[i] = 0.f;
             const bf16* bp = T2 + (size_t)(32 * ct + r) * 512 + 8 * hh;
-#pragma unroll 8
-            for (int s = 0; s < 32; ++s) { const bf16x8v bf = *(const bf16x8v*)(bp + 16 * s); const bf16x8v af = *(const LAS bf16x8v*)(uc + (32 * rt + r) * UP + 32 * s + 16 * hh);
-                acc = __builtin_amdgcn_mfma_f32_32x32x16_bf16(af, bf, acc, 0, 0, 0); }
+            bf16x8v bq[32];
+#pragma unroll
+            for (int s = 0; s < 32; ++s) bq[s] = *(const bf16x8v*)(bp + 16 * s);
+            asm volatile("" ::: "memory");
+#pragma unroll
+            for (int s = 0; s < 32; ++s) { const bf16x8v af = *(const LAS bf16x8v*)(uc + (32 * rt + r) * UP + 32 * s + 16 * hh);
+                acc = __builtin_amdgcn_mfma_f32_32x32x16_bf16(af, bq[s], acc, 0, 0, 0); }
 #pragma unroll
             for (int i = 0; i < 16; ++i) eL[(32 * rt + (i & 3) + 8 * (i >> 2) + 4 * hh) * 128 + 32 * ct + r] = acc[i];
         }
@@ -1048,21 +951,42 @@
                 const float er = eL[ch * 128 + lane], ei = eL[ch * 128 + 64 + lane]; const float nr = a32[0] * hr - a32[1] * hi + er, ni = a32[0] * hi + a32[1] * hr + ei; hr = nr; hi = ni; } }
         __syncthreads();
         const float dsk = P.in[I_OD_D][o_idx * 1024 + g * 16 + (r & 15)];
-#pragma unroll
-        for (int cti = 0; cti < 2; ++cti) { const int ct = wave + 8 * cti; f32x16 acc0, acc1;
-#pragma unroll
-            for (int i = 0; i < 16; ++i) { acc0[i] = 0.f; acc1[i] = 0.f; }
-            const bf16* bp = TT + (size_t)(32 * ct + r) * 640 + 8 * hh;
-#pragma unroll 8
-            for (int s = 0; s < 40; ++s) { const bf16x8v bf = *(const bf16x8v*)(bp + 16 * s);
-                const bf16x8v a0 = *(const LAS bf16x8v*)(uc + r * UP + 32 * s + 16 * hh), a1 = *(const LAS bf16x8v*)(uc + (32 + r) * UP + 32 * s + 16 * hh);
-                acc0 = __builtin_amdgcn_mfma_f32_32x32x16_bf16(a0, bf, acc0, 0, 0, 0); acc1 = __builtin_amdgcn_mfma_f32_32x32x16_bf16(a1, bf, acc1, 0, 0, 0); }
-            const int n = 32 * ct + r, j = n >> 4, cp = n & 15;
-#pragma unroll
-            for (int rt = 0; rt < 2; ++rt)
-#pragma unroll
-                for (int i = 0; i < 16; ++i) { const int ch = 32 * rt + (i & 3) + 8 * (i >> 2) + 4 * hh; const float y = (rt ? acc1[i] : acc0[i]) + dsk * bf2f(*(const LAS unsigned short*)(uc + ch * UP + n * 2));
-                    Z[((size_t)b * SEQ + 32 * ch + j) * 1024 + g * 16 + cp] = f2bf(gelu_tanh(y)); }
+        {
+            f32x16 acc[2][2];
+#pragma unroll
+            for (int a = 0; a < 2; ++a)
+#pragma unroll
+                for (int c = 0; c < 2; ++c)
+#pragma unroll
+                    for (int i = 0; i < 16; ++i) acc[a][c][i] = 0.f;
+            const bf16* bp0 = TT + (size_t)(32 * wave + r) * 640 + 8 * hh; const bf16* bp1 = bp0 + (size_t)256 * 640;
+            bf16x8v bq[2][5][2];
+#pragma unroll
+            for (int s = 0; s < 5; ++s) { bq[0][s][0] = *(const bf16x8v*)(bp0 + 16 * s); bq[0][s][1] = *(const bf16x8v*)(bp1 + 16 * s); }
+#pragma unroll
+            for (int bt = 0; bt < 8; ++bt) {
+                if (bt < 7) {
+#pragma unroll
+                    for (int s = 0; s < 5; ++s) { bq[(bt + 1) & 1][s][0] = *(const bf16x8v*)(bp0 + 16 * (5 * (bt + 1) + s)); bq[(bt + 1) & 1][s][1] = *(const bf16x8v*)(bp1 + 16 * (5 * (bt + 1) + s)); } }
+                asm volatile("" ::: "memory");
+#pragma unroll
+                for (int s8 = 0; s8 < 5; ++s8) { const int s = 5 * bt + s8; const bf16x8v b0 = bq[bt & 1][s8][0], b1 = bq[bt & 1][s8][1];
+                    const bf16x8v a0 = *(const LAS bf16x8v*)(uc + r * UP + 32 * s + 16 * hh), a1 = *(const LAS bf16x8v*)(uc + (32 + r) * UP + 32 * s + 16 * hh);
+                    acc[0][0] = __builtin_amdgcn_mfma_f32_32x32x16_bf16(a0, b0, acc[0][0], 0, 0, 0); acc[1][0] = __builtin_amdgcn_mfma_f32_32x32x16_bf16(a1, b0, acc[1][0], 0, 0, 0);
+                    acc[0][1] = __builtin_amdgcn_mfma_f32_32x32x16_bf16(a0, b1, acc[0][1], 0, 0, 0); acc[1][1] = __builtin_amdgcn_mfma_f32_32x32x16_bf16(a1, b1, acc[1][1], 0, 0, 0); }
+            }
+            __syncthreads();
+#pragma unroll
+            for (int cti = 0; cti < 2; ++cti) { const int n = 32 * (wave + 8 * cti) + r;
+#pragma unroll
+                for (int rt = 0; rt < 2; ++rt)
+#pragma unroll
+                    for (int i = 0; i < 16; ++i) { const int ch = 32 * rt + (i & 3) + 8 * (i >> 2) + 4 * hh; LAS unsigned short* up = (LAS unsigned short*)(uc + ch * UP + n * 2);
+                        *up = f2bf(gelu_tanh(acc[rt][cti][i] + dsk * bf2f(*up))); } }
+            __syncthreads();
+#pragma unroll
+            for (int q = 0; q < 8; ++q) { const int p = tid + 512 * q, t = p >> 1, hf = p & 1;
+                *(u32x4*)(Z + ((size_t)b * SEQ + t) * 1024 + g * 16 + hf * 8) = *(const LAS u32x4*)(uc + (t >> 5) * UP + ((t & 31) * 16 + hf * 8) * 2); }
         }
     }
 }
@@ -1087,31 +1011,34 @@
         const float gab = P.in[I_EV_GA_B][e * 1024 + ch0 + c16], gxb = P.in[I_EV_GX_B][e * 1024 + ch0 + c16];
         const float sp8 = -8.0f * log1pf(expf(-P.in[I_EV_LAMBDA][e * 1024 + ch0 + c16]));
         if (tid < 16) carry[tid] = 0.f;
+        u32x4 xin[11];
+#pragma unroll
+        for (int i = 0; i < 11; ++i) { const int tt = 8 * rg - 3 + i; xin[i] = (tt >= 0) ? *(const u32x4*)(XB + (size_t)(b * SEQ + tt) * 1024 + blk * 128 + cg * 8) : (u32x4){0u, 0u, 0u, 0u}; }
+        __syncthreads();
         for (int tc = 0; tc < 8; ++tc) { const int t0 = tc * 256;
-            __syncthreads();
-            {
-                u32x4 xin[11];
-#pragma unroll
-                for (int i = 0; i < 11; ++i) { const int tt = t0 + 8 * rg - 3 + i;
-                    xin[i] = (tt >= 0) ? *(const u32x4*)(XB + (size_t)(b * SEQ + tt) * 1024 + blk * 128 + cg * 8) : (u32x4){0u, 0u, 0u, 0u}; }
-#pragma unroll
-                for (int j = 0; j < 8; ++j) { float o[8];
-#pragma unroll
-                    for (int q = 0; q < 8; ++q) o[q] = cb[q];
-#pragma unroll
-                    for (int i = 0; i < 4; ++i) { const u32x4 x = xin[j + i];
-                        o[0] += cw[i][0] * bf_lo(x.x); o[1] += cw[i][1] * bf_hi(x.x); o[2] += cw[i][2] * bf_lo(x.y); o[3] += cw[i][3] * bf_hi(x.y);
-                        o[4] += cw[i][4] * bf_lo(x.z); o[5] += cw[i][5] * bf_hi(x.z); o[6] += cw[i][6] * bf_lo(x.w); o[7] += cw[i][7] * bf_hi(x.w); }
-                    u32x4 w; w.x = cvt_pk_bf16(o[0], o[1]); w.y = cvt_pk_bf16(o[2], o[3]); w.z = cvt_pk_bf16(o[4], o[5]); w.w = cvt_pk_bf16(o[6], o[7]);
-                    *(LAS u32x4*)(xcL + (8 * rg + j) * 272 + cg * 16) = w; }
-            }
+#pragma unroll
+            for (int j = 0; j < 8; ++j) { float o[8];
+#pragma unroll
+                for (int q = 0; q < 8; ++q) o[q] = cb[q];
+#pragma unroll
+                for (int i = 0; i < 4; ++i) { const u32x4 x = xin[j + i];
+                    o[0] += cw[i][0] * bf_lo(x.x); o[1] += cw[i][1] * bf_hi(x.x); o[2] += cw[i][2] * bf_lo(x.y); o[3] += cw[i][3] * bf_hi(x.y);
+                    o[4] += cw[i][4] * bf_lo(x.z); o[5] += cw[i][5] * bf_hi(x.z); o[6] += cw[i][6] * bf_lo(x.w); o[7] += cw[i][7] * bf_hi(x.w); }
+                u32x4 w; w.x = cvt_pk_bf16(o[0], o[1]); w.y = cvt_pk_bf16(o[2], o[3]); w.z = cvt_pk_bf16(o[4], o[5]); w.w = cvt_pk_bf16(o[6], o[7]);
+                *(LAS u32x4*)(xcL + (8 * rg + j) * 272 + cg * 16) = w; }
+            if (tc < 7) {
+#pragma unroll
+                for (int i = 0; i < 11; ++i) xin[i] = *(const u32x4*)(XB + (size_t)(b * SEQ + t0 + 256 + 8 * rg - 3 + i) * 1024 + blk * 128 + cg * 8); }
+            float ybv[8];
+#pragma unroll
+            for (int i = 0; i < 8; ++i) ybv[i] = bf2f(YB[(size_t)(b * SEQ + t0 + 8 * rg + i) * 1024 + ch0 + cg]);
             __syncthreads();
 #pragma unroll
             for (int rb = 0; rb < 2; ++rb) { const int row0 = 32 * wave + 16 * rb;
                 f32x4 accr = {0.f, 0.f, 0.f, 0.f}, acci = {0.f, 0.f, 0.f, 0.f};
 #pragma unroll
-                for (int s = 0; s < 4; ++s) { const bf16x8v af = *(const LAS bf16x8v*)(xcL + (row0 + c16) * 272 + 64 * s + 16 * kq);
-                    accr = __builtin_amdgcn_mfma_f32_16x16x32_bf16(af, bfr[s], accr, 0, 0, 0); acci = __builtin_amdgcn_mfma_f32_16x16x32_bf16(af, bfi[s], acci, 0, 0, 0); }
+                for (int s2 = 0; s2 < 4; ++s2) { const bf16x8v af = *(const LAS bf16x8v*)(xcL + (row0 + c16) * 272 + 64 * s2 + 16 * kq);
+                    accr = __builtin_amdgcn_mfma_f32_16x16x32_bf16(af, bfr[s2], accr, 0, 0, 0); acci = __builtin_amdgcn_mfma_f32_16x16x32_bf16(af, bfi[s2], acci, 0, 0, 0); }
 #pragma unroll
                 for (int i = 0; i < 4; ++i) { const int row = row0 + 4 * kq + i;
                     const float rr = 1.0f / (1.0f + __expf(-(accr[i] + gab))), ig = 1.0f / (1.0f + __expf(-(acci[i] + gxb)));
@@ -1123,15 +1050,18 @@
             float av[8], bv[8], A = 1.f, B = 0.f;
 #pragma unroll
             for (int i = 0; i < 8; ++i) { av[i] = aL[(8 * rg + i) * 16 + cg]; bv[i] = bL[(8 * rg + i) * 16 + cg]; B = av[i] * B + bv[i]; A *= av[i]; }
-            sA[rg * 16 + cg] = A; sB[rg * 16 + cg] = B;
+            { const float a1 = __shfl_up(A, 16), b1 = __shfl_up(B, 16); if (lane >= 16) { B = A * b1 + B; A = A * a1; }
+              const float a2 = __shfl_up(A, 32), b2 = __shfl_up(B, 32); if (lane >= 32) { B = A * b2 + B; A = A * a2; } }
+            if (lane >= 48) { sA[wave * 16 + cg] = A; sB[wave * 16 + cg] = B; }
+            const float ape = __shfl_up(A, 16), bpe = __shfl_up(B, 16);
             __syncthreads();
-            float h = carry[cg];
-            for (int j = 0; j < rg; ++j) h = sA[j * 16 + cg] * h + sB[j * 16 + cg];
-#pragma unroll
-            for (int i = 0; i < 8; ++i) { h = av[i] * h + bv[i]; const size_t row = (size_t)(b * SEQ + t0 + 8 * rg + i);
-                MIX[row * 2048 + 1024 + ch0 + cg] = f2bf(h * bf2f(YB[row * 1024 + ch0 + cg])); }
-            __syncthreads();
-            if (rg == 31) carry[cg] = h;
+            float h = carry[(tc & 1) * 16 + cg];
+            for (int w = 0; w < wave; ++w) h = sA[w * 16 + cg] * h + sB[w * 16 + cg];
+            if (lane >= 16) h = ape * h + bpe;
+#pragma unroll
+            for (int i = 0; i < 8; ++i) { h = av[i] * h + bv[i];
+                MIX[(size_t)(b * SEQ + t0 + 8 * rg + i) * 2048 + 1024 + ch0 + cg] = f2bf(h * ybv[i]); }
+            if (rg == 31 && tc < 7) carry[((tc + 1) & 1) * 16 + cg] = h;
         }
     }
 }
@@ -1148,6 +1078,9 @@
 #endif
 #ifndef NREP_BAR
 #define NREP_BAR 1
+#endif
+#ifndef NREP_GO
+#define NREP_GO 1
 #endif
 #ifndef NREP_E
 #define NREP_E 1
@@ -1210,10 +1143,11 @@
                 { FRESH_IDS(); if (TAIL_INPROJ && tails && rep + 1 == NREP_G && l == 1 && fbx >= 128) conv_range(kp, lds, 2, 6784, 8064, fbx - 128, 128, fwave, flane); } }
         }
         if (odd) SEAM(pb + 4);
-        if (RUN(pb + 6)) for (int rep = 0; rep < NREP_G; ++rep) { KPREF(P, kp); const int kwave_ = kwave; PHASE_IDS(); const bf16* MIX = (const bf16*)(P.ws + WS_MIX); const float* mod = (const float*)(P.ws + WS_MOD);
+        if (RUN(pb + 6)) for (int rep = 0; rep < NREP_G * NREP_GO; ++rep) { KPREF(P, kp); const int kwave_ = kwave; PHASE_IDS(); const bf16* MIX = (const bf16*)(P.ws + WS_MIX); const float* mod = (const float*)(P.ws + WS_MOD);
             const bf16* W = odd ? (const bf16*)(P.ws + WS_W_ODOUT) + (size_t)e * DM * DM : (const bf16*)(P.ws + WS_W_EVOUT) + (size_t)e * DM * DM;
             pg8::Gemm g{MIX, W, MT, DM, DM}; pg8::StaticOrder S; S.init(MT, DM, G, bx);
-            pg8::EpiResid E{l == 0 ? P.in[I_X] : P.out, rep + 1 < NREP_G ? (float*)(P.ws + 710 * MiB) : P.out, mod + (size_t)l * 4 * 12288 + 2 * DM, rep + 1 < NREP_G ? nullptr : (bf16*)(P.ws + WS_H), P.in[I_NORM_FFN] + l * DM, mod + (size_t)l * 4 * 12288 + 4 * DM, (float*)(P.ws + WS_SS) + (size_t)(2 * l + 1) * MT * 32};
+            const bool dry = rep + 1 < NREP_G * NREP_GO;
+            pg8::EpiResid E{l == 0 ? P.in[I_X] : nullptr, (const bf16*)(P.ws + WS_XRES), dry ? (bf16*)(P.ws + 710 * MiB) : (bf16*)(P.ws + WS_XRES), nullptr, mod + (size_t)l * 4 * 12288 + 2 * DM, dry ? nullptr : (bf16*)(P.ws + WS_H), P.in[I_NORM_FFN] + l * DM, mod + (size_t)l * 4 * 12288 + 4 * DM, (float*)(P.ws + WS_SS) + (size_t)(2 * l + 1) * MT * 32};
             pg8::gemm_phase<pg8::EpiResid, pg8::StaticOrder, true, true>(lds, g, S, E, tid);
         }
         SEAM(pb + 6);
@@ -1230,7 +1164,8 @@
             { pg8::Unit fu; int lastpm = -1; for (int i = 0; S.next(i, fu); ++i) if (fu.pm != lastpm) { lastpm = fu.pm;
                 ffn_fix_panel((const float*)(P.ws + WS_HALO_F), (const float*)(P.ws + WS_HALO_L), (bf16*)(P.ws + WS_ACT), P.in[I_FFN_CONV_W] + (size_t)l * 3 * DFF2, P.in[I_FFN_CONV_B] + (size_t)l * DFF2, fu.pm, tid); }
               asm volatile("s_waitcnt vmcnt(0)" ::: "memory"); __syncthreads(); }
-            pg8::EpiResid E{P.out, rep + 1 < NREP_G ? (float*)(P.ws + 710 * MiB) : P.out, mod + (size_t)l * 4 * 12288 + 5 * DM, (rep + 1 < NREP_G || l == NLAYER - 1) ? nullptr : (bf16*)(P.ws + WS_H), P.in[I_NORM_MIX] + (l + 1 < NLAYER ? l + 1 : l) * DM, mod + (size_t)(l + 1 < NLAYER ? l + 1 : l) * 4 * 12288 + DM, (float*)(P.ws + WS_SS) + (size_t)(2 * l + 2) * MT * 32};
+            const bool dry = rep + 1 < NREP_G, last = l == NLAYER - 1;
+            pg8::EpiResid E{nullptr, (const bf16*)(P.ws + WS_XRES), dry ? (bf16*)(P.ws + 710 * MiB) : (bf16*)(P.ws + WS_XRES), (last && !dry) ? P.out : nullptr, mod + (size_t)l * 4 * 12288 + 5 * DM, (dry || last) ? nullptr : (bf16*)(P.ws + WS_H), P.in[I_NORM_MIX] + (last ? l : l + 1) * DM, mod + (size_t)(last ? l : l + 1) * 4 * 12288 + DM, (float*)(P.ws + WS_SS) + (size_t)(2 * l + 2) * MT * 32};
             pg8::gemm_phase<pg8::EpiResid, pg8::StaticOrder, true, true>(lds, g, S, E, tid);
         }
         SEAM(pb + 10);
```

Measured after the change: 3.860 ms. 1.02x faster.
